# Optimization experiments

Measured on AMD Instinct MI355X. Metric: run time of the kernel, lower is better.

The kernel has to match this reference:

```python
"""Hybrid parallel-head-group backbone (4 layers) for a latent diffusion / flow-matching generator.

Each layer: adaLN-modulated RMSNorm -> ONE combined input projection whose columns are split among
three head groups (gated DeltaNet, windowed GQA with sink, HGRN2), all reading the same normalised input,
outputs concatenated -> ONE output projection -> gated residual; then adaLN-modulated RMSNorm ->
squared-ReLU MLP -> gated residual. Context tokens are an un-noised prefix passing through the same
weights (modulated by c_ctx), reading only context; latent tokens read context + latent.

Inputs:  x (BATCH, SEQ, D_MODEL), c (BATCH, D_MODEL), ctx (BATCH, CTX_LEN, D_MODEL), c_ctx (D_MODEL,),
         per-layer weights stacked over DEPTH.
Output:  (BATCH, SEQ, D_MODEL) latent stream after the final RMSNorm.
"""
import math
import jax
import jax.numpy as jnp
from jax import lax

D_MODEL = 1024
BATCH = 16
SEQ = 2048
DEPTH = 4

GRID_W = 64
CTX_LEN = 256
HEAD_DIM = 64
DN_HEADS = 4
DN_WIDTH = DN_HEADS * HEAD_DIM
DN_CHUNK = 64
CONV_W = 5
SWA_HEADS = 8
SWA_KV_HEADS = 2
SWA_GROUP = SWA_HEADS // SWA_KV_HEADS
SWA_WIDTH = SWA_HEADS * HEAD_DIM
SWA_KV_WIDTH = SWA_KV_HEADS * HEAD_DIM
WINDOW = 128
SWA_BLOCK = 128
ROPE_BASE = 10000.0
HG_HEADS = 4
HG_WIDTH = HG_HEADS * HEAD_DIM
HG_CHUNK = 64
D_MIX = DN_WIDTH + SWA_WIDTH + HG_WIDTH
D_FF = 4 * D_MODEL
N_MOD = 6
EPS = 1e-6
F32 = jnp.float32
IN_SIZES = (3 * DN_WIDTH, DN_WIDTH, 2 * DN_HEADS, 2 * DN_HEADS,
            SWA_WIDTH, SWA_KV_WIDTH, SWA_KV_WIDTH,
            HG_WIDTH, 2 * HG_WIDTH, HG_WIDTH, HG_WIDTH)
D_IN = 4 * DN_WIDTH + 4 * DN_HEADS + SWA_WIDTH + 2 * SWA_KV_WIDTH + 5 * HG_WIDTH


def rmsnorm(x, gain):
    xf = x.astype(F32)
    y = xf * lax.rsqrt(jnp.mean(xf * xf, axis=-1, keepdims=True) + EPS)
    return (y * gain.astype(F32)).astype(x.dtype)


def modulate(h, shift, scale):
    return h * (1 + scale) + shift


def to_heads(a, n):
    B, T, _ = a.shape
    return a.reshape(B, T, n, -1).transpose(0, 2, 1, 3)


def from_heads(a):
    B, H, T, d = a.shape
    return a.transpose(0, 2, 1, 3).reshape(B, T, H * d)


def l2norm(a):
    a = a.astype(F32)
    return a * lax.rsqrt(jnp.sum(a * a, axis=-1, keepdims=True) + EPS)


def head_norm_gate(o, gain, gate):
    o = o * lax.rsqrt(jnp.mean(o * o, axis=-1, keepdims=True) + EPS) * gain.astype(F32)
    return (from_heads(o) * jax.nn.silu(gate.astype(F32))).astype(gate.dtype)


def centred_conv(a, w):
    pad = CONV_W // 2
    return lax.conv_general_dilated(a, w[:, None, :], (1,), [(pad, pad)],
                                    dimension_numbers=('NWC', 'WIO', 'NWC'),
                                    feature_group_count=a.shape[-1])


def split_in(p):
    out, start = [], 0
    for size in IN_SIZES:
        out.append(p[..., start:start + size])
        start += size
    return out


def flip_t(a, d):
    return jnp.flip(a, axis=2) if d else a


def to_chunks(a, C):
    B, H, T = a.shape[:3]
    return jnp.moveaxis(a.reshape((B, H, T // C, C) + a.shape[3:]), 2, 0)


def from_chunks(a):
    a = jnp.moveaxis(a, 0, 2)
    return a.reshape(a.shape[:2] + (-1,) + a.shape[4:])


def axial_rope_tables(T):
    rows = T // GRID_W
    row = jnp.repeat(jnp.arange(rows), GRID_W).astype(F32)
    col = jnp.tile(jnp.arange(GRID_W), rows).astype(F32)
    half = HEAD_DIM // 2
    inv = ROPE_BASE ** (-jnp.arange(0, half, 2, dtype=F32) / half)
    ang = jnp.concatenate([row[:, None] * inv, col[:, None] * inv], axis=-1)
    return jnp.cos(ang), jnp.sin(ang)


def apply_rope(a, cos, sin):
    a1, a2 = a[..., :HEAD_DIM // 2], a[..., HEAD_DIM // 2:]
    return jnp.concatenate([a1 * cos - a2 * sin, a1 * sin + a2 * cos], axis=-1)


def gated_delta_scan(q, k, v, beta, g, S0):
    """Chunkwise gated delta rule S_t = a_t (I - b_t k_t k_t^T) S_{t-1} + b_t k_t v_t^T, o_t = S_t^T q_t.
    q,k,v (B,H,T,d) f32, beta/g (B,H,T) with g = log a_t, S0 (B,H,dk,dv). Returns o (B,H,T,dv), S_T."""
    C = DN_CHUNK
    tri = jnp.tril(jnp.ones((C, C), bool))
    strict = jnp.tril(jnp.ones((C, C), bool), -1)
    eye = jnp.eye(C, dtype=F32)

    def step(S, blk):
        qi, ki, vi, bi, gi = blk
        gc = jnp.cumsum(gi, axis=-1)
        decay = jnp.exp(jnp.where(tri, gc[..., :, None] - gc[..., None, :], -jnp.inf))
        kb = ki * bi[..., None]
        a = jnp.where(strict, jnp.einsum('bhid,bhjd->bhij', kb, ki) * decay, 0.0) + eye
        rhs = jnp.concatenate([vi * bi[..., None], kb * jnp.exp(gc)[..., None]], axis=-1)
        uw = lax.linalg.triangular_solve(a, rhs, left_side=True, lower=True, unit_diagonal=True)
        u, w = uw[..., :HEAD_DIM], uw[..., HEAD_DIM:]
        v_new = u - jnp.einsum('bhck,bhkv->bhcv', w, S)
        scores = jnp.einsum('bhid,bhjd->bhij', qi, ki) * decay
        o = (jnp.einsum('bhck,bhkv->bhcv', qi * jnp.exp(gc)[..., None], S)
             + jnp.einsum('bhij,bhjv->bhiv', scores, v_new))
        g_last = gc[..., -1:]
        S = (S * jnp.exp(g_last)[..., None]
             + jnp.einsum('bhck,bhcv->bhkv', ki * jnp.exp(g_last - gc)[..., None], v_new))
        return S, o

    S, o = lax.scan(step, S0, tuple(to_chunks(t, C) for t in (q, k, v, beta, g)))
    return from_chunks(o), S


def gla_scan(q, k, v, logf, S0):
    """Chunkwise HGRN2 recurrence S_t = diag(f_t) S_{t-1} + k_t v_t^T (k_t = 1 - f_t), o_t = S_t^T q_t.
    q,k,logf (B,H,T,dk), v (B,H,T,dv) f32, S0 (B,H,dk,dv)."""
    C = HG_CHUNK
    tri = jnp.tril(jnp.ones((C, C), bool))[:, :, None]

    def step(S, blk):
        qi, ki, vi, lfi = blk
        bc = jnp.cumsum(lfi, axis=2)
        decay = jnp.exp(jnp.where(tri, bc[:, :, :, None, :] - bc[:, :, None, :, :], -jnp.inf))
        scores = jnp.einsum('bhik,bhijk,bhjk->bhij', qi, decay, ki)
        o = (jnp.einsum('bhij,bhjv->bhiv', scores, vi)
             + jnp.einsum('bhck,bhkv->bhcv', qi * jnp.exp(bc), S))
        b_last = bc[:, :, -1:, :]
        S = (S * jnp.exp(b_last)[:, :, 0, :, None]
             + jnp.einsum('bhck,bhcv->bhkv', ki * jnp.exp(b_last - bc), vi))
        return S, o

    S, o = lax.scan(step, S0, tuple(to_chunks(t, C) for t in (q, k, v, logf)))
    return from_chunks(o), S


def deltanet_group(p_lat, p_ctx, conv_w, A_log, dt_bias, norm_g, need_ctx):
    def prep(qkv, a, b):
        qkv = jax.nn.silu(centred_conv(qkv, conv_w))
        q, k, v = jnp.split(qkv, 3, axis=-1)
        q = l2norm(to_heads(q, DN_HEADS)) * HEAD_DIM ** -0.5
        k = l2norm(to_heads(k, DN_HEADS))
        v = to_heads(v, DN_HEADS).astype(F32)
        B, T, _ = a.shape
        a = a.reshape(B, T, 2, DN_HEADS).astype(F32)
        g = -jnp.exp(A_log.astype(F32)) * jax.nn.softplus(a + dt_bias.astype(F32))
        beta = jax.nn.sigmoid(b.reshape(B, T, 2, DN_HEADS).astype(F32))
        return q, k, v, g.transpose(2, 0, 3, 1), beta.transpose(2, 0, 3, 1)

    qkv_l, gate_l, a_l, b_l = p_lat
    qkv_c, gate_c, a_c, b_c = p_ctx
    ql, kl, vl, gl, bl = prep(qkv_l, a_l, b_l)
    qc, kc, vc, gc, bc = prep(qkv_c, a_c, b_c)
    B, H = ql.shape[:2]
    o_l = jnp.zeros_like(vl)
    o_c = jnp.zeros_like(vc)
    for d in range(2):
        S0 = jnp.zeros((B, H, HEAD_DIM, HEAD_DIM), F32)
        oc, S_ctx = gated_delta_scan(flip_t(qc, d), flip_t(kc, d), flip_t(vc, d),
                                     flip_t(bc[d], d), flip_t(gc[d], d), S0)
        ol, _ = gated_delta_scan(flip_t(ql, d), flip_t(kl, d), flip_t(vl, d),
                                 flip_t(bl[d], d), flip_t(gl[d], d), S_ctx)
        o_l = o_l + flip_t(ol, d)
        o_c = o_c + flip_t(oc, d)
    y_l = head_norm_gate(o_l, norm_g, gate_l)
    y_c = head_norm_gate(o_c, norm_g, gate_c) if need_ctx else None
    return y_l, y_c


def swa_group(q_l, k_l, v_l, q_c, k_c, v_c, sink, cos, sin, need_ctx):
    B, T, _ = q_l.shape
    L = k_c.shape[1]
    nb, Bk = T // SWA_BLOCK, SWA_BLOCK
    scale = HEAD_DIM ** -0.5
    ql = apply_rope(to_heads(q_l, SWA_HEADS).astype(F32), cos, sin) * scale
    kl = apply_rope(to_heads(k_l, SWA_KV_HEADS).astype(F32), cos, sin)
    vl = to_heads(v_l, SWA_KV_HEADS).astype(F32)
    kc = to_heads(k_c, SWA_KV_HEADS).astype(F32)
    vc = to_heads(v_c, SWA_KV_HEADS).astype(F32)
    sink = sink.astype(F32).reshape(SWA_KV_HEADS, SWA_GROUP)
    qb = ql.reshape(B, SWA_KV_HEADS, SWA_GROUP, nb, Bk, HEAD_DIM)

    def band(a):
        ap = jnp.pad(a, ((0, 0), (0, 0), (Bk, Bk), (0, 0))).reshape(B, SWA_KV_HEADS, nb + 2, Bk, HEAD_DIM)
        return jnp.concatenate([ap[:, :, :-2], ap[:, :, 1:-1], ap[:, :, 2:]], axis=3)

    kb, vb = band(kl), band(vl)
    blk = jnp.arange(nb)[:, None]
    qpos = blk * Bk + jnp.arange(Bk)[None, :]
    kpos = (blk - 1) * Bk + jnp.arange(3 * Bk)[None, :]
    valid = ((jnp.abs(qpos[:, :, None] - kpos[:, None, :]) <= WINDOW)
             & (kpos[:, None, :] >= 0) & (kpos[:, None, :] < T))
    s_loc = jnp.where(valid, jnp.einsum('bhgnqd,bhnkd->bhgnqk', qb, kb), -jnp.inf)
    s_ctx = jnp.einsum('bhgnqd,bhld->bhgnql', qb, kc)
    s_sink = jnp.broadcast_to(sink[None, :, :, None, None, None], s_loc.shape[:-1] + (1,))
    p = jax.nn.softmax(jnp.concatenate([s_loc, s_ctx, s_sink], axis=-1), axis=-1)
    o = (jnp.einsum('bhgnqk,bhnkd->bhgnqd', p[..., :3 * Bk], vb)
         + jnp.einsum('bhgnql,bhld->bhgnqd', p[..., 3 * Bk:3 * Bk + L], vc))
    y_l = from_heads(o.reshape(B, SWA_HEADS, T, HEAD_DIM)).astype(q_l.dtype)
    y_c = None
    if need_ctx:
        qc = (to_heads(q_c, SWA_HEADS).astype(F32) * scale).reshape(B, SWA_KV_HEADS, SWA_GROUP, L, HEAD_DIM)
        s_cc = jnp.einsum('bhgld,bhmd->bhglm', qc, kc)
        s_sk = jnp.broadcast_to(sink[None, :, :, None, None], s_cc.shape[:-1] + (1,))
        pc = jax.nn.softmax(jnp.concatenate([s_cc, s_sk], axis=-1), axis=-1)
        oc = jnp.einsum('bhglm,bhmd->bhgld', pc[..., :L], vc)
        y_c = from_heads(oc.reshape(B, SWA_HEADS, L, HEAD_DIM)).astype(q_c.dtype)
    return y_l, y_c


def hgrn2_group(p_lat, p_ctx, lb, norm_g, need_ctx):
    lbh = lb.astype(F32).reshape(2, HG_HEADS, HEAD_DIM)

    def prep(q, f, i):
        B, T, _ = f.shape
        z = f.reshape(B, T, 2, HG_HEADS, HEAD_DIM).astype(F32)
        logf = jnp.logaddexp(jnp.log(lbh), jnp.log1p(-lbh) + jax.nn.log_sigmoid(z))
        k = (1 - lbh) * jax.nn.sigmoid(-z)
        perm = (2, 0, 3, 1, 4)
        return (to_heads(q, HG_HEADS).astype(F32), to_heads(i, HG_HEADS).astype(F32),
                k.transpose(perm), logf.transpose(perm))

    q_l, f_l, i_l, gate_l = p_lat
    q_c, f_c, i_c, gate_c = p_ctx
    ql, vl, kl, lfl = prep(q_l, f_l, i_l)
    qc, vc, kc, lfc = prep(q_c, f_c, i_c)
    B = ql.shape[0]
    o_l = jnp.zeros_like(vl)
    o_c = jnp.zeros_like(vc)
    for d in range(2):
        S0 = jnp.zeros((B, HG_HEADS, HEAD_DIM, HEAD_DIM), F32)
        oc, S_ctx = gla_scan(flip_t(qc, d), flip_t(kc[d], d), flip_t(vc, d), flip_t(lfc[d], d), S0)
        ol, _ = gla_scan(flip_t(ql, d), flip_t(kl[d], d), flip_t(vl, d), flip_t(lfl[d], d), S_ctx)
        o_l = o_l + flip_t(ol, d)
        o_c = o_c + flip_t(oc, d)
    y_l = head_norm_gate(o_l, norm_g, gate_l)
    y_c = head_norm_gate(o_c, norm_g, gate_c) if need_ctx else None
    return y_l, y_c


def mixer_layer(hl, hc, w_in, w_out, dn_conv, dn_A_log, dn_dt_bias, dn_norm, swa_sink,
                hg_lb, hg_norm, cos, sin, need_ctx):
    pl = split_in(hl @ w_in)
    pc = split_in(hc @ w_in)
    dn_l, dn_c = deltanet_group(pl[0:4], pc[0:4], dn_conv, dn_A_log, dn_dt_bias, dn_norm, need_ctx)
    sw_l, sw_c = swa_group(pl[4], pl[5], pl[6], pc[4], pc[5], pc[6], swa_sink, cos, sin, need_ctx)
    hg_l, hg_c = hgrn2_group(pl[7:11], pc[7:11], hg_lb, hg_norm, need_ctx)
    yl = jnp.concatenate([dn_l, sw_l, hg_l], axis=-1) @ w_out
    yc = jnp.concatenate([dn_c, sw_c, hg_c], axis=-1) @ w_out if need_ctx else None
    return yl, yc


def sqrelu_mlp(h, w1, w2):
    return jnp.square(jax.nn.relu(h @ w1)) @ w2


def setup_inputs(seed: int = 0) -> dict:
    key = jax.random.key(seed)
    ks = jax.random.split(key, 20)

    def nrm(k, shape, s):
        return jax.random.normal(k, shape, F32) * s

    dt = jnp.exp(jax.random.uniform(ks[11], (DEPTH, 2, DN_HEADS), F32, math.log(1e-3), math.log(1e-1)))
    return {
        'x': nrm(ks[0], (BATCH, SEQ, D_MODEL), 1.0),
        'c': nrm(ks[1], (BATCH, D_MODEL), 1.0),
        'ctx': nrm(ks[2], (BATCH, CTX_LEN, D_MODEL), 1.0),
        'c_ctx': nrm(ks[3], (D_MODEL,), 1.0),
        'w_ada': nrm(ks[4], (DEPTH, D_MODEL, N_MOD * D_MODEL), 0.5 * D_MODEL ** -0.5),
        'b_ada': nrm(ks[5], (DEPTH, N_MOD * D_MODEL), 0.01),
        'norm1': 1.0 + nrm(ks[6], (DEPTH, D_MODEL), 0.02),
        'norm2': 1.0 + nrm(ks[7], (DEPTH, D_MODEL), 0.02),
        'w_in': nrm(ks[8], (DEPTH, D_MODEL, D_IN), D_MODEL ** -0.5),
        'dn_conv': nrm(ks[9], (DEPTH, CONV_W, 3 * DN_WIDTH), CONV_W ** -0.5),
        'dn_A_log': jnp.log(jax.random.uniform(ks[10], (DEPTH, 2, DN_HEADS), F32, 1.0, 16.0)),
        'dn_dt_bias': dt + jnp.log(-jnp.expm1(-dt)),
        'dn_norm': 1.0 + nrm(ks[12], (DEPTH, HEAD_DIM), 0.02),
        'swa_sink': nrm(ks[13], (DEPTH, SWA_HEADS), 0.5),
        'hg_lb_logits': nrm(ks[14], (2, DEPTH, HG_WIDTH), 0.5),
        'hg_norm': 1.0 + nrm(ks[15], (DEPTH, HEAD_DIM), 0.02),
        'w_out': nrm(ks[16], (DEPTH, D_MIX, D_MODEL), D_MIX ** -0.5),
        'w_ff1': nrm(ks[17], (DEPTH, D_MODEL, D_FF), D_MODEL ** -0.5),
        'w_ff2': nrm(ks[18], (DEPTH, D_FF, D_MODEL), D_FF ** -0.5),
        'norm_f': 1.0 + nrm(ks[19], (D_MODEL,), 0.02),
    }


def reference(x, c, ctx, c_ctx, w_ada, b_ada, norm1, norm2, w_in, dn_conv, dn_A_log, dn_dt_bias,
              dn_norm, swa_sink, hg_lb_logits, hg_norm, w_out, w_ff1, w_ff2, norm_f):
    B, T, _ = x.shape
    cos, sin = axial_rope_tables(T)
    lb_all = jnp.cumsum(jax.nn.softmax(hg_lb_logits.astype(F32), axis=1), axis=1)
    lb_all = lb_all - lb_all[:, :1]
    xl, xc = x, ctx
    for l in range(DEPTH):
        need_ctx = l < DEPTH - 1
        ml = (jax.nn.silu(c) @ w_ada[l] + b_ada[l]).reshape(B, N_MOD, 1, D_MODEL)
        mc = (jax.nn.silu(c_ctx) @ w_ada[l] + b_ada[l]).reshape(1, N_MOD, 1, D_MODEL)
        hl = modulate(rmsnorm(xl, norm1[l]), ml[:, 0], ml[:, 1])
        hc = modulate(rmsnorm(xc, norm1[l]), mc[:, 0], mc[:, 1])
        yl, yc = mixer_layer(hl, hc, w_in[l], w_out[l], dn_conv[l], dn_A_log[l], dn_dt_bias[l],
                             dn_norm[l], swa_sink[l], lb_all[:, l], hg_norm[l], cos, sin, need_ctx)
        xl = xl + ml[:, 2] * yl
        xl = xl + ml[:, 5] * sqrelu_mlp(modulate(rmsnorm(xl, norm2[l]), ml[:, 3], ml[:, 4]), w_ff1[l], w_ff2[l])
        if need_ctx:
            xc = xc + mc[:, 2] * yc
            xc = xc + mc[:, 5] * sqrelu_mlp(modulate(rmsnorm(xc, norm2[l]), mc[:, 3], mc[:, 4]), w_ff1[l], w_ff2[l])
    return rmsnorm(xl, norm_f)
```

## Files before the change

kernel.hip:

```cpp
#include <hip/hip_runtime.h>
#include <hip/hip_cooperative_groups.h>
#include <cstdio>
#include <cstdint>
namespace cg = cooperative_groups;

__device__ __forceinline__ int lane_id_fresh() { unsigned m = ~0u; asm volatile("" : "+s"(m)); return (int)__builtin_amdgcn_mbcnt_hi(m, __builtin_amdgcn_mbcnt_lo(m, 0u)); }
namespace pg8 {
#define PG8_LAS __attribute__((address_space(3)))
typedef unsigned short bf16_t;
typedef short bf16x8 __attribute__((ext_vector_type(8)));
typedef float f32x4 __attribute__((ext_vector_type(4)));
typedef unsigned u32x4 __attribute__((ext_vector_type(4)));
constexpr int BM = 256, BK = 64, HALF = 128, HTB = HALF * BK * 2  , STAGE_BYTES = 8 * HTB, NXCD = 8, WGM = 8;

__host__ __device__ __forceinline__ int lds_byte(int r, int c) { const int st = (r >> 4) * 2 + (c >> 5), rr = r & 15, cc = c & 31, ob = rr * 64 + cc * 2; return st * 1024 + (ob ^ (((ob >> 9) & 1) << 5)); }
__host__ __device__ __forceinline__ void stage_rc(int b, int& R, int& C) { const int st = b / 1024, sb = b % 1024, swz = sb ^ (((sb >> 9) & 1) << 5); R = (st >> 1) * 16 + swz / 64; C = (st & 1) * 32 + (swz % 64) / 2; }
__host__ __device__ __forceinline__ int perm32(int rho) { const int n = rho >> 4, i = rho & 15; return 8 * (i >> 2) + 4 * n + (i & 3); }

struct Unit { int pm, pn; };
struct Gemm { const bf16_t* A; const bf16_t* Bt; int M, N, K; };

struct StaticOrder {
    int nM, nN, nwg, G, c;
    __host__ __device__ void init(int M, int N, int G_, int c_) { nM = M / BM; nN = N / BM; nwg = nM * nN; G = G_; c = c_; }
    __host__ __device__ bool next(int i, Unit& u) const {
        const long L = (long)i * G + c; if (L >= nwg) return false;
        int wgid = (int)L; { const int q = nwg / NXCD, r = nwg % NXCD, xcd = wgid % NXCD, off = wgid / NXCD; wgid = (xcd < r ? xcd * (q + 1) : r * (q + 1) + (xcd - r) * q) + off; }
        const int nig = WGM * nN, gid = wgid / nig, fm = gid * WGM, gsz = (nM - fm) < WGM ? (nM - fm) : WGM;
        u.pm = fm + ((wgid % nig) % gsz); u.pn = (wgid % nig) / gsz; return true;
    }
    __device__ __forceinline__ void a_ready(const Unit&) const {}
    __device__ __forceinline__ void done(const Unit&) const {}
};

struct Order2 {
    StaticOrder so; int lat;
    __host__ __device__ void init(int N, int G_, int c_, int lat_) { lat = lat_; so.init(lat_ ? 32768 : 36864, N, G_, c_); }
    __host__ __device__ bool next(int i, Unit& u) const { if (!so.next(i, u)) return false; if (lat) u.pm = (u.pm >> 3) * 9 + 1 + (u.pm & 7); return true; }
    __device__ __forceinline__ void a_ready(const Unit&) const {}
    __device__ __forceinline__ void done(const Unit&) const {}
};
__device__ __forceinline__ unsigned cvt_pk_bf16(float lo, float hi) { unsigned r; asm volatile("v_cvt_pk_bf16_f32 %0, %1, %2" : "=v"(r) : "v"(lo), "v"(hi)); return r; }

template <int ACT  > struct EpiBf16 {
    static constexpr bool PERM = true, AFTER_DRAIN = false;
    bf16_t* O; int ldc;
    __device__ __forceinline__ void operator()(const f32x4 (&acc)[2][2][4][2], const Unit& u, int wr, int wc, int fr, int fq) const {
        const int row0 = u.pm * BM + wr * 64 + fr; const int col0 = u.pn * BM + wc * 32 + 8 * fq;
#pragma unroll
        for (int ai = 0; ai < 2; ++ai)
#pragma unroll
            for (int m = 0; m < 4; ++m) { bf16_t* rowp = O + (size_t)(row0 + ai * HALF + m * 16) * ldc + col0;
#pragma unroll
                for (int bj = 0; bj < 2; ++bj) { f32x4 v0 = acc[ai][bj][m][0], v1 = acc[ai][bj][m][1];
                    if (ACT == 1) {
#pragma unroll
                        for (int e = 0; e < 4; ++e) { float a = fmaxf(v0[e], 0.f), b = fmaxf(v1[e], 0.f); v0[e] = a * a; v1[e] = b * b; } }
                    u32x4 w; w.x = cvt_pk_bf16(v0[0], v0[1]); w.y = cvt_pk_bf16(v0[2], v0[3]); w.z = cvt_pk_bf16(v1[0], v1[1]); w.w = cvt_pk_bf16(v1[2], v1[3]);
                    *(u32x4*)(rowp + bj * HALF) = w; } }
    }
};
struct EpiRes {
    static constexpr bool PERM = false, AFTER_DRAIN = false;
    float* Xl; float* Xc; const float* gates;
    __device__ __forceinline__ void operator()(const f32x4 (&acc)[2][2][4][2], const Unit& u, int wr, int wc, int fr, int fq) const {
        const int b = u.pm / 9, tt = u.pm - b * 9;
        float* base = (tt == 0) ? Xc + ((size_t)(b * 256) << 10) : Xl + ((size_t)(b * 2048 + (tt - 1) * 256) << 10);
        const float* g = gates + (size_t)((tt == 0) ? 16 : b) * 6144;
        const int col0 = u.pn * BM + wc * 32 + 4 * fq;
        float* rp0 = base + ((size_t)(wr * 64 + fr) << 10) + col0;
#pragma unroll
        for (int bj = 0; bj < 2; ++bj)
#pragma unroll
            for (int n = 0; n < 2; ++n) { const f32x4 gvv = *(const f32x4*)(g + col0 + bj * HALF + n * 16);
#pragma unroll
                for (int ai = 0; ai < 2; ++ai) {
#pragma unroll
                    for (int m = 0; m < 4; ++m) { f32x4* pp = (f32x4*)(rp0 + (size_t)(ai * HALF + m * 16) * 1024 + bj * HALF + n * 16); f32x4 xv = *pp; xv = xv + gvv * acc[ai][bj][m][n]; *pp = xv; }
                    asm volatile("" ::: "memory"); } }
    }
};
template <class Epi, class Sched, bool ALIGN_EPI = false, bool SP2 = false>
__device__ __forceinline__ void gemm_phase(PG8_LAS unsigned char* lds, const Gemm g, const Sched& S, const Epi& E, const int wvs) {
    const int tid = wvs * 64 + lane_id_fresh(); const int wid = __builtin_amdgcn_readfirstlane(tid >> 6), lane = tid & 63, wr = wid >> 2, wc = wid & 3, fr = lane & 15, fq = lane >> 4;
    const int K = g.K, nt = K / BK;
    unsigned voffA[2], voffB[2];
#pragma unroll
    for (int i = 0; i < 2; ++i) { int R, C; stage_rc(tid * 16 + i * 8192, R, C); const int Rb = Epi::PERM ? ((R & ~31) + perm32(R & 31)) : R;
        voffA[i] = (unsigned)(R * K + C) * 2u; voffB[i] = (unsigned)(Rb * K + C) * 2u; }
    const size_t kstep = (size_t)(BK * 2);
    const size_t hstep = (size_t)HALF * K * 2;
    const size_t tstep = 2 * hstep;
    const unsigned ldsw = (unsigned)wid * 1024u;
    const int aoff = lds_byte(wr * 64 + fr, fq * 8), boff = lds_byte(wc * 32 + fr, fq * 8);
#define PG8_SA(b, h) (((b) * 2 + (h)) * HTB)
#define PG8_SB(b, h) ((4 + (b) * 2 + (h)) * HTB)
#define PG8_STAGE(bufoff, gbase, voff) do { _Pragma("unroll") for (int _i = 0; _i < 2; ++_i) \
        __builtin_amdgcn_global_load_lds((const unsigned*)((const char*)(gbase) + (voff)[_i]), (PG8_LAS unsigned*)(lds + (bufoff) + ldsw + _i * 8192), 16, 0, 0); } while (0)
#define PG8_LDA(dst, b, h) do { _Pragma("unroll") for (int m = 0; m < 4; ++m) _Pragma("unroll") for (int k = 0; k < 2; ++k) dst[m][k] = *(const PG8_LAS bf16x8*)(lds + PG8_SA(b, h) + aoff + m * 2048 + k * 1024); } while (0)
#define PG8_LDB(dst, b, h) do { _Pragma("unroll") for (int n = 0; n < 2; ++n) _Pragma("unroll") for (int k = 0; k < 2; ++k) dst[n][k] = *(const PG8_LAS bf16x8*)(lds + PG8_SB(b, h) + boff + n * 2048 + k * 1024); } while (0)
#define PG8_MMA(ai, bj, At, Bt) do { __builtin_amdgcn_s_setprio(1); _Pragma("unroll") for (int m = 0; m < 4; ++m) _Pragma("unroll") for (int n = 0; n < 2; ++n) _Pragma("unroll") for (int k = 0; k < 2; ++k) \
        acc[ai][bj][m][n] = __builtin_amdgcn_mfma_f32_16x16x32_bf16(Bt[n][k], At[m][k], acc[ai][bj][m][n], 0, 0, 0); __builtin_amdgcn_s_setprio(0); } while (0)
#define PG8_WAIT_V(n) asm volatile("s_waitcnt vmcnt(" #n ")" ::: "memory")
#define PG8_WAIT_L(n) asm volatile("s_waitcnt lgkmcnt(" #n ")" ::: "memory")
#define PG8_BAR __builtin_amdgcn_s_barrier()
#define PG8_SCHED __builtin_amdgcn_sched_barrier(0)
    Unit cur, nxt; int ui = 0;
    if (!S.next(0, cur)) return;
    f32x4 acc[2][2][4][2];
#pragma unroll
    for (int a = 0; a < 2; ++a)
#pragma unroll
        for (int b = 0; b < 2; ++b)
#pragma unroll
            for (int m = 0; m < 4; ++m)
#pragma unroll
                for (int n = 0; n < 2; ++n) acc[a][b][m][n] = (f32x4){0.f, 0.f, 0.f, 0.f};
    bf16x8 At[4][2], B0[2][2], B1[2][2];
    const char* cA = (const char*)g.A + (size_t)cur.pm * tstep; const char* cB = (const char*)g.Bt + (size_t)cur.pn * tstep;
    S.a_ready(cur);
    if constexpr (SP2) {
        PG8_STAGE(PG8_SB(0, 0), cB, voffB); PG8_STAGE(PG8_SB(0, 1), cB + hstep, voffB); PG8_STAGE(PG8_SA(0, 0), cA, voffA); PG8_STAGE(PG8_SA(0, 1), cA + hstep, voffA);
        if (wr == 1) PG8_BAR;
        PG8_WAIT_V(2); PG8_BAR;
        PG8_STAGE(PG8_SB(1, 0), cB + kstep, voffB); PG8_STAGE(PG8_SA(1, 0), cA + kstep, voffA); PG8_STAGE(PG8_SB(1, 1), cB + hstep + kstep, voffB);
        PG8_WAIT_V(6); PG8_BAR;
    } else {
        PG8_STAGE(PG8_SB(0, 0), cB, voffB); PG8_STAGE(PG8_SA(0, 0), cA, voffA); PG8_STAGE(PG8_SB(0, 1), cB + hstep, voffB); PG8_STAGE(PG8_SA(0, 1), cA + hstep, voffA);
        if (wr == 1) PG8_BAR;
        PG8_WAIT_V(4); PG8_BAR;
        PG8_STAGE(PG8_SB(1, 0), cB + kstep, voffB); PG8_STAGE(PG8_SA(1, 0), cA + kstep, voffA); PG8_STAGE(PG8_SB(1, 1), cB + hstep + kstep, voffB);
        PG8_WAIT_V(6); PG8_BAR;
    }
    for (;;) {
        const bool has_next = S.next(ui + 1, nxt);
        const char* nA = has_next ? (const char*)g.A + (size_t)nxt.pm * tstep : cA; const char* nB = has_next ? (const char*)g.Bt + (size_t)nxt.pn * tstep : cB;
        for (int t = 0; t < nt; t += 2) {
            const bool last = (t == nt - 2);
            const char* a1 = cA + (size_t)(t + 1) * kstep;
            const char* a2 = last ? nA : cA + (size_t)(t + 2) * kstep; const char* b2 = last ? nB : cB + (size_t)(t + 2) * kstep;
            const char* a3 = a2 + kstep; const char* b3 = b2 + kstep;
            if (last && has_next) S.a_ready(nxt);
            if constexpr (SP2) {
            PG8_LDB(B0, 0, 0); PG8_LDB(B1, 0, 1); PG8_SCHED; PG8_LDA(At, 0, 0); PG8_STAGE(PG8_SA(1, 1), a1 + hstep, voffA);
            PG8_WAIT_V(8); PG8_WAIT_L(0); PG8_BAR; PG8_MMA(0, 0, At, B0); PG8_MMA(0, 1, At, B1); PG8_BAR; PG8_SCHED;
            PG8_LDA(At, 0, 1); PG8_STAGE(PG8_SB(0, 0), b2, voffB); PG8_STAGE(PG8_SB(0, 1), b2 + hstep, voffB); PG8_STAGE(PG8_SA(0, 0), a2, voffA);
            PG8_WAIT_V(8); PG8_WAIT_L(0); PG8_BAR; PG8_MMA(1, 0, At, B0); PG8_MMA(1, 1, At, B1); PG8_BAR; PG8_SCHED;
            PG8_LDB(B0, 1, 0); PG8_LDB(B1, 1, 1); PG8_SCHED; PG8_LDA(At, 1, 0); PG8_STAGE(PG8_SA(0, 1), a2 + hstep, voffA);
            PG8_WAIT_V(8); PG8_WAIT_L(0); PG8_BAR; PG8_MMA(0, 0, At, B0); PG8_MMA(0, 1, At, B1); PG8_BAR; PG8_SCHED;
            PG8_LDA(At, 1, 1); PG8_STAGE(PG8_SB(1, 0), b3, voffB); PG8_STAGE(PG8_SB(1, 1), b3 + hstep, voffB); PG8_STAGE(PG8_SA(1, 0), a3, voffA);
            PG8_WAIT_V(8); PG8_WAIT_L(0); PG8_BAR; PG8_MMA(1, 0, At, B0); PG8_MMA(1, 1, At, B1); PG8_BAR; PG8_SCHED;
            } else {
            PG8_LDB(B0, 0, 0); PG8_SCHED; PG8_LDA(At, 0, 0); PG8_STAGE(PG8_SA(1, 1), a1 + hstep, voffA);
            PG8_WAIT_L(8); PG8_BAR; PG8_WAIT_L(0); PG8_MMA(0, 0, At, B0); PG8_BAR; PG8_SCHED;
            PG8_LDB(B1, 0, 1); PG8_STAGE(PG8_SB(0, 0), b2, voffB);
            PG8_BAR; PG8_WAIT_L(0); PG8_MMA(0, 1, At, B1); PG8_BAR;
            PG8_LDA(At, 0, 1); PG8_STAGE(PG8_SA(0, 0), a2, voffA);
            PG8_BAR; PG8_WAIT_L(0); PG8_MMA(1, 0, At, B0); PG8_BAR; PG8_SCHED;
            PG8_STAGE(PG8_SB(0, 1), b2 + hstep, voffB);
            PG8_WAIT_V(6); PG8_BAR; PG8_MMA(1, 1, At, B1); PG8_BAR;
            PG8_LDB(B0, 1, 0); PG8_SCHED; PG8_LDA(At, 1, 0); PG8_STAGE(PG8_SA(0, 1), a2 + hstep, voffA);
            PG8_WAIT_L(8); PG8_BAR; PG8_WAIT_L(0); PG8_MMA(0, 0, At, B0); PG8_BAR; PG8_SCHED;
            PG8_LDB(B1, 1, 1); PG8_STAGE(PG8_SB(1, 0), b3, voffB);
            PG8_BAR; PG8_WAIT_L(0); PG8_MMA(0, 1, At, B1); PG8_BAR;
            PG8_LDA(At, 1, 1); PG8_STAGE(PG8_SA(1, 0), a3, voffA);
            PG8_BAR; PG8_WAIT_L(0); PG8_MMA(1, 0, At, B0); PG8_BAR; PG8_SCHED;
            PG8_STAGE(PG8_SB(1, 1), b3 + hstep, voffB);
            PG8_WAIT_V(6); PG8_BAR; PG8_MMA(1, 1, At, B1); PG8_BAR;
            }
        }
        if constexpr (ALIGN_EPI) { if (wr == 0) PG8_BAR; }
        if constexpr (!Epi::AFTER_DRAIN) { E(acc, cur, wr, wc, fr, fq); S.done(cur); }
        if (!has_next) break;
#pragma unroll
        for (int a = 0; a < 2; ++a)
#pragma unroll
            for (int b = 0; b < 2; ++b)
#pragma unroll
                for (int m = 0; m < 4; ++m)
#pragma unroll
                    for (int n = 0; n < 2; ++n) acc[a][b][m][n] = (f32x4){0.f, 0.f, 0.f, 0.f};
        cur = nxt; cA = nA; cB = nB; ++ui;
        if constexpr (ALIGN_EPI) { if (wr == 1) PG8_BAR; }
    }
    PG8_WAIT_V(0);
    if constexpr (!ALIGN_EPI) { if (wr == 0) PG8_BAR; }
    PG8_BAR;
    if constexpr (Epi::AFTER_DRAIN) { E.fused(acc, cur, wr, wc, fr, fq, lds, wid, lane); S.done(cur); }
#undef PG8_SA
#undef PG8_SB
#undef PG8_STAGE
#undef PG8_LDA
#undef PG8_LDB
#undef PG8_MMA
#undef PG8_WAIT_V
#undef PG8_WAIT_L
#undef PG8_BAR
#undef PG8_SCHED
}
}

constexpr int D = 1024, BATCH = 16, SEQ = 2048, CTX = 256, DEPTH = 4;
constexpr int TPB = CTX + SEQ;
constexpr int M = BATCH * TPB;
constexpr int DIN = 3088, NP = 3072, DFF = 4096;
constexpr int PC_DNQ = 0, PC_DNG = 768, PC_SQ = 1024, PC_SK = 1536, PC_SV = 1664, PC_HQ = 1792, PC_HF = 2048, PC_HI = 2560, PC_HG = 2816;
constexpr float EPS = 1e-6f;
constexpr size_t MiB = 1u << 20;
constexpr size_t WS_CTL = 0, WS_MODS = 1 * MiB, WS_ROPE = 3 * MiB, WS_LB = 3 * MiB + 512 * 1024, WS_AB = 4 * MiB;
constexpr size_t WS_WIN = 7 * MiB, WS_WOUT = 13 * MiB, WS_W1 = 15 * MiB, WS_W2 = 23 * MiB, WS_XC = 32 * MiB, WS_HY = 48 * MiB, WS_P = 120 * MiB;
constexpr size_t WS_OD = WS_P + 216 * MiB, WS_END = WS_P + 288 * MiB;
constexpr int LDS_BYTES = 147456;
constexpr int NWAVES = 8, NTHR = 512;

#define LAS __attribute__((address_space(3)))
typedef unsigned short bf16_t;
typedef float f32x4 __attribute__((ext_vector_type(4)));
typedef short bf16x8 __attribute__((ext_vector_type(8)));
typedef short s16x4 __attribute__((ext_vector_type(4)));
typedef unsigned u32x4 __attribute__((ext_vector_type(4)));
typedef unsigned u32x2 __attribute__((ext_vector_type(2)));

struct Params {
    const float *x, *c, *ctx, *c_ctx, *w_ada, *b_ada, *norm1, *norm2, *w_in, *dn_conv, *dn_A_log, *dn_dt_bias, *dn_norm, *swa_sink, *hg_lb, *hg_norm, *w_out, *w_ff1, *w_ff2, *norm_f;
    float* out; unsigned char* ws;
};

__device__ __forceinline__ float bflo(unsigned u) { return __uint_as_float(u << 16); }
__device__ __forceinline__ float bfhi(unsigned u) { return __uint_as_float(u & 0xffff0000u); }
__device__ __forceinline__ unsigned pk2(float lo, float hi) { return pg8::cvt_pk_bf16(lo, hi); }
__device__ __forceinline__ bf16_t bf1(float f) { unsigned u = __float_as_uint(f); u += 0x7fffu + ((u >> 16) & 1u); return (bf16_t)(u >> 16); }
__device__ __forceinline__ float siluf(float v) { return v / (1.f + __expf(-v)); }
__device__ __forceinline__ float sigmf(float v) { return 1.f / (1.f + __expf(-v)); }
__device__ __forceinline__ float wave_sum(float v) {
#pragma unroll
    for (int o = 1; o < 64; o <<= 1) v += __shfl_xor(v, o);
    return v;
}
template <int CTRL> __device__ __forceinline__ float dpp(float x) { return __builtin_bit_cast(float, __builtin_amdgcn_mov_dpp(__builtin_bit_cast(int, x), CTRL, 0xf, 0xf, true)); }
constexpr int XOR1 = 0xB1, XOR2 = 0x4E, XOR7 = 0x141;
__device__ __forceinline__ float sum8(float v) { v += dpp<XOR1>(v); v += dpp<XOR2>(v); v += dpp<XOR7>(v); return v; }
__device__ __forceinline__ float xrow16_max(float x) {
    auto s = __builtin_amdgcn_permlane16_swap(__float_as_uint(x), __float_as_uint(x), false, false);
    x = fmaxf(__uint_as_float(s[0]), __uint_as_float(s[1]));
    auto t = __builtin_amdgcn_permlane32_swap(__float_as_uint(x), __float_as_uint(x), false, false);
    return fmaxf(__uint_as_float(t[0]), __uint_as_float(t[1]));
}
__device__ __forceinline__ float xrow16_sum(float x) {
    auto s = __builtin_amdgcn_permlane16_swap(__float_as_uint(x), __float_as_uint(x), false, false);
    x = __uint_as_float(s[0]) + __uint_as_float(s[1]);
    auto t = __builtin_amdgcn_permlane32_swap(__float_as_uint(x), __float_as_uint(x), false, false);
    return __uint_as_float(t[0]) + __uint_as_float(t[1]);
}
__device__ __forceinline__ const float* xrow_c(const float* Xl, const float* Xc, int r) { const int b = r / TPB, t = r - b * TPB; return t < CTX ? Xc + ((size_t)(b * CTX + t) << 10) : Xl + ((size_t)(b * SEQ + t - CTX) << 10); }
__device__ __forceinline__ int cidx(int r) { const int b = r / TPB, t = r - b * TPB; return t < CTX ? 16 : b; }

__device__ __forceinline__ void phase_prologue(const Params& p, LAS unsigned char* lds, const int wvs) {
    const int tid = wvs * 64 + lane_id_fresh(); const int lane = tid & 63, w = tid >> 6;
    float* mods = (float*)(p.ws + WS_MODS);
    LAS float* sc = (LAS float*)lds;
    LAS float* red = (LAS float*)(lds + 81920);
    for (int idx = tid; idx < 17 * 1024; idx += NTHR) { const int ci = idx >> 10, k = idx & 1023; const float v = ci < 16 ? p.c[ci * 1024 + k] : p.c_ctx[k]; sc[k * 20 + ci] = v / (1.f + expf(-v)); }
    __syncthreads();
    for (int it = blockIdx.x; it < DEPTH * 96; it += gridDim.x) {
        const int l = it / 96, cgp = it - l * 96, col = cgp * 64 + lane;
        float acc[17];
#pragma unroll
        for (int i = 0; i < 17; ++i) acc[i] = 0.f;
        const float* wp = p.w_ada + ((size_t)l * 1024 + w * 128) * 6144 + col;
#pragma unroll 8
        for (int kk = 0; kk < 128; ++kk) {
            const float wv = wp[(size_t)kk * 6144];
            const LAS f32x4* s4 = (const LAS f32x4*)(sc + (w * 128 + kk) * 20);
            const f32x4 s0 = s4[0], s1 = s4[1], s2 = s4[2], s3 = s4[3]; const float s16 = sc[(w * 128 + kk) * 20 + 16];
#pragma unroll
            for (int e = 0; e < 4; ++e) { acc[e] += wv * s0[e]; acc[4 + e] += wv * s1[e]; acc[8 + e] += wv * s2[e]; acc[12 + e] += wv * s3[e]; }
            acc[16] += wv * s16;
        }
#pragma unroll
        for (int i = 0; i < 17; ++i) red[(w * 17 + i) * 64 + lane] = acc[i];
        __syncthreads();
        for (int idx = tid; idx < 17 * 64; idx += NTHR) { const int i = idx >> 6, cl = idx & 63; float s = 0.f;
#pragma unroll
            for (int ww = 0; ww < 8; ++ww) s += red[(ww * 17 + i) * 64 + cl];
            mods[((size_t)l * 17 + i) * 6144 + cgp * 64 + cl] = s + p.b_ada[l * 6144 + cgp * 64 + cl]; }
        __syncthreads();
    }
    const int gt = blockIdx.x * NTHR + tid, GT = gridDim.x * NTHR;
    { float* rc = (float*)(p.ws + WS_ROPE); float* rs = rc + 2048 * 32;
      for (int idx = gt; idx < 2048 * 32; idx += GT) { const int t = idx >> 5, d = idx & 31; const float pos = (float)(d < 16 ? (t >> 6) : (t & 63));
          const float inv = expf(-(float)(d & 15) * (9.210340371976184f / 16.f)); const float ang = pos * inv; rc[idx] = cosf(ang); rs[idx] = sinf(ang); } }
    { float* LB = (float*)(p.ws + WS_LB);
      for (int idx = gt; idx < 2 * 256; idx += GT) { const int d = idx >> 8, cc = idx & 255; float v[DEPTH]; float mx = -1e30f;
#pragma unroll
          for (int l = 0; l < DEPTH; ++l) { v[l] = p.hg_lb[(d * DEPTH + l) * 256 + cc]; mx = fmaxf(mx, v[l]); }
          float s = 0.f;
#pragma unroll
          for (int l = 0; l < DEPTH; ++l) { v[l] = expf(v[l] - mx); s += v[l]; }
          float cum = 0.f;
#pragma unroll
          for (int l = 0; l < DEPTH; ++l) { if (l > 0) cum += v[l] / s; LB[(d * DEPTH + l) * 256 + cc] = cum; } } }
    { const f32x4* src = (const f32x4*)p.x; f32x4* dst = (f32x4*)p.out; for (int i = gt; i < BATCH * SEQ * D / 4; i += GT) dst[i] = src[i];
      const f32x4* s2 = (const f32x4*)p.ctx; f32x4* d2 = (f32x4*)(p.ws + WS_XC); for (int i = gt; i < BATCH * CTX * D / 4; i += GT) d2[i] = s2[i]; }
}

__device__ __forceinline__ void transpose_item(const float* W, int K, int ldw, int scol0, bf16_t* WT, int n0, int k0, LAS float* scr, int lane) {
#pragma unroll 8
    for (int i = 0; i < 32; ++i) { const int kk = 2 * i + (lane >> 5); scr[kk * 33 + (lane & 31)] = W[(size_t)(k0 + kk) * ldw + scol0 + (lane & 31)]; }
    asm volatile("s_waitcnt lgkmcnt(0)" ::: "memory");
    const int c = lane & 7;
#pragma unroll
    for (int j = 0; j < 4; ++j) { const int n = (lane >> 3) + 8 * j; const LAS float* s = scr + (8 * c) * 33 + n;
        u32x4 o; o.x = pk2(s[0 * 33], s[1 * 33]); o.y = pk2(s[2 * 33], s[3 * 33]); o.z = pk2(s[4 * 33], s[5 * 33]); o.w = pk2(s[6 * 33], s[7 * 33]);
        *(u32x4*)(WT + (size_t)(n0 + n) * K + k0 + 8 * c) = o; }
    asm volatile("s_waitcnt lgkmcnt(0)" ::: "memory");
}

template <bool FIRST> __device__ __forceinline__ void phase_norm(const Params& p, int l, LAS unsigned char* lds, const int wvs) {
    const int tid = wvs * 64 + lane_id_fresh(); const int lane = tid & 63, w = tid >> 6;
    const int gw = blockIdx.x * NWAVES + w, NGW = gridDim.x * NWAVES;
    const float* mods = (const float*)(p.ws + WS_MODS);
    LAS float* wab = (LAS float*)lds;
    if (FIRST) {
        LAS float* scr = (LAS float*)(lds + 65536 + w * 8704);
        constexpr int I_IN = 16 * 96, I_OUT = 16 * 32, I_1 = 16 * 128, I_2 = 64 * 32;
        for (int it = gw; it < I_IN + I_OUT + I_1 + I_2; it += NGW) {
            int r = it;
            if (r < I_IN) { const int kb = r / 96, nb = r - kb * 96; const int n0 = nb * 32; transpose_item(p.w_in + (size_t)l * D * DIN, D, DIN, n0 + (n0 >= 1024 ? 16 : 0), (bf16_t*)(p.ws + WS_WIN), n0, kb * 64, scr, lane); continue; }
            r -= I_IN;
            if (r < I_OUT) { const int kb = r / 32, nb = r - kb * 32; transpose_item(p.w_out + (size_t)l * D * D, D, D, nb * 32, (bf16_t*)(p.ws + WS_WOUT), nb * 32, kb * 64, scr, lane); continue; }
            r -= I_OUT;
            if (r < I_1) { const int kb = r / 128, nb = r - kb * 128; transpose_item(p.w_ff1 + (size_t)l * D * DFF, D, DFF, nb * 32, (bf16_t*)(p.ws + WS_W1), nb * 32, kb * 64, scr, lane); continue; }
            r -= I_1;
            { const int kb = r / 32, nb = r - kb * 32; transpose_item(p.w_ff2 + (size_t)l * DFF * D, DFF, D, nb * 32, (bf16_t*)(p.ws + WS_W2), nb * 32, kb * 64, scr, lane); }
        }
        const float* wi = p.w_in + (size_t)l * D * DIN + 1024;
        for (int idx = tid; idx < 4096; idx += NTHR) { const int k = idx >> 2, j4 = (idx & 3) * 4; const f32x4 v = *(const f32x4*)(wi + (size_t)k * DIN + j4);
#pragma unroll
            for (int e = 0; e < 4; ++e) wab[(j4 + e) * 1024 + k] = v[e]; }
        __syncthreads();
    }
    const float* nw = (FIRST ? p.norm1 : p.norm2) + l * D;
    bf16_t* H = (bf16_t*)(p.ws + WS_HY);
    float* AB = (float*)(p.ws + WS_AB);
    const float* Xc = (const float*)(p.ws + WS_XC);
    for (int r = gw; r < M; r += NGW) {
        if (!FIRST && l == DEPTH - 1 && (r % TPB) < CTX) continue;
        const f32x4* xr = (const f32x4*)xrow_c(p.out, Xc, r) + lane;
        f32x4 v[4]; float ss = 0.f;
#pragma unroll
        for (int j = 0; j < 4; ++j) { v[j] = xr[64 * j]; ss += (v[j][0] * v[j][0] + v[j][1] * v[j][1]) + (v[j][2] * v[j][2] + v[j][3] * v[j][3]); }
        const float rstd = rsqrtf(wave_sum(ss) * (1.f / D) + EPS);
        const float* md = mods + ((size_t)l * 17 + cidx(r)) * 6144 + (FIRST ? 0 : 3 * 1024);
        float acc[16];
#pragma unroll
        for (int o = 0; o < 16; ++o) acc[o] = 0.f;
        u32x2* hp = (u32x2*)(H + (size_t)r * D) + lane;
#pragma unroll
        for (int j = 0; j < 4; ++j) { const int k = 4 * (lane + 64 * j);
            const f32x4 g = *(const f32x4*)(nw + k), sh = *(const f32x4*)(md + k), sl = *(const f32x4*)(md + 1024 + k);
            f32x4 h;
#pragma unroll
            for (int e = 0; e < 4; ++e) h[e] = (v[j][e] * rstd * g[e]) * (1.f + sl[e]) + sh[e];
            u32x2 o2; o2.x = pk2(h[0], h[1]); o2.y = pk2(h[2], h[3]); hp[64 * j] = o2;
            if (FIRST) {
#pragma unroll
                for (int o = 0; o < 16; ++o) { const f32x4 wv = *(const LAS f32x4*)(wab + o * 1024 + k); acc[o] += (h[0] * wv[0] + h[1] * wv[1]) + (h[2] * wv[2] + h[3] * wv[3]); }
            }
        }
        if (FIRST) { float outv = 0.f;
#pragma unroll
            for (int o = 0; o < 16; ++o) { const float s = wave_sum(acc[o]); if (lane == o) outv = s; }
            if (lane < 16) AB[(size_t)r * 16 + lane] = outv; }
    }
}

constexpr int SST = 68;
constexpr int HST = 72;
__device__ __forceinline__ bf16x8 ldA_perm(const LAS bf16_t* base, int row, int s, int fq) {
    const LAS bf16_t* ap = base + row * HST + s * 32 + fq * 4; const u32x2 lo = *(const LAS u32x2*)ap, hi = *(const LAS u32x2*)(ap + 16);
    u32x4 av; av[0] = lo[0]; av[1] = lo[1]; av[2] = hi[0]; av[3] = hi[1]; return __builtin_bit_cast(bf16x8, av);
}
__device__ __forceinline__ bf16x8 packB(const f32x4& a, const f32x4& b) {
    u32x4 pb; pb[0] = bf1(a[0]) | ((unsigned)bf1(a[1]) << 16); pb[1] = bf1(a[2]) | ((unsigned)bf1(a[3]) << 16); pb[2] = bf1(b[0]) | ((unsigned)bf1(b[1]) << 16); pb[3] = bf1(b[2]) | ((unsigned)bf1(b[3]) << 16);
    return __builtin_bit_cast(bf16x8, pb);
}
__device__ __forceinline__ void dn_seq(const Params& p, int l, int s, LAS unsigned char* lds, const int wvs) {
    const int tid = wvs * 64 + lane_id_fresh(); const int lane = tid & 63;
    const int b = s >> 3, h = (s >> 1) & 3, d = s & 1;
    LAS float* qs = (LAS float*)lds; LAS float* ks = qs + 64 * SST; LAS float* vs = ks + 64 * SST;
    LAS bf16_t* QH = (LAS bf16_t*)(vs + 64 * SST); LAS bf16_t* KH = QH + 64 * HST; LAS bf16_t* KTT = KH + 64 * HST; LAS bf16_t* LM = KTT + 64 * HST; LAS bf16_t* SCM = LM + 64 * HST; LAS bf16_t* OB = SCM + 64 * HST;
    LAS float* LF = (LAS float*)(OB + 64 * HST);
    LAS bf16_t* DI = (LAS bf16_t*)(LF + 4 * 16 * 17);
    LAS float* GC = (LAS float*)(DI + 4 * 16 * 24); LAS float* EG = GC + 64; LAS float* BETA = EG + 64; LAS float* GL = BETA + 64;
    const bf16_t* P = (const bf16_t*)(p.ws + WS_P);
    const float* AB = (const float*)(p.ws + WS_AB);
    bf16_t* OD = (bf16_t*)(p.ws + WS_OD) + (size_t)d * M * 512 + h * 64;
    const float* cw = p.dn_conv + (size_t)l * 5 * 768;
    const float nA = -expf(p.dn_A_log[(l * 2 + d) * 4 + h]); const float dtb = p.dn_dt_bias[(l * 2 + d) * 4 + h];
    const int fr = lane & 15, fq = lane >> 4;
    const int V = wvs & 3, half = wvs >> 2;
    const f32x4 zero4 = (f32x4){0.f, 0.f, 0.f, 0.f};
    constexpr int RST = 200;
    LAS bf16_t* RAW = KTT;
    const int c4 = tid % 48, tg = tid / 48;
    float wc[5][4];
    { const int ch = c4 * 4, pcol = (ch >> 6) * 256 + h * 64 + (ch & 63);
#pragma unroll
      for (int t = 0; t < 5; ++t) { const f32x4 w4 = *(const f32x4*)(cw + t * 768 + pcol); wc[t][0] = w4[0]; wc[t][1] = w4[1]; wc[t][2] = w4[2]; wc[t][3] = w4[3]; } }
    LAS float* cdst = ((c4 >> 4) == 0 ? qs : ((c4 >> 4) == 1 ? ks : vs)) + (c4 & 15) * 4;
    u32x4 praw[4]; float pa = 0.f, pb_ = 0.f;
    { const int nc0 = d == 0 ? 0 : 3; const int base0 = b * TPB + nc0 * 64, lo0 = b * TPB, hi0 = b * TPB + CTX;
#pragma unroll
      for (int k = 0; k < 4; ++k) { const int q = tid + NTHR * k; const int rr = q / 24, pc = q - rr * 24; const int r = base0 - 2 + rr;
          praw[k] = (q < 68 * 24 && r >= lo0 && r < hi0) ? *(const u32x4*)(P + (size_t)r * NP + (pc >> 3) * 256 + h * 64 + (pc & 7) * 8) : (u32x4){0u, 0u, 0u, 0u}; }
      if (wvs == 0) { const int r = base0 + (d ? 63 - lane : lane); pa = AB[(size_t)r * 16 + d * 4 + h]; pb_ = AB[(size_t)r * 16 + 8 + d * 4 + h]; } }
    f32x4 Sacc[4];
#pragma unroll
    for (int T = 0; T < 4; ++T) Sacc[T] = zero4;
    for (int ci = 0; ci < 36; ++ci) {
        const int nc = d == 0 ? ci : (ci < 4 ? 3 - ci : 39 - ci);
        const int base = b * TPB + nc * 64, seg_lo = b * TPB + (nc < 4 ? 0 : CTX), seg_hi = b * TPB + (nc < 4 ? CTX : TPB);
#pragma unroll
        for (int k = 0; k < 4; ++k) { const int q = tid + NTHR * k; if (q < 68 * 24) { const int rr = q / 24, pc = q - rr * 24; *(LAS u32x4*)(RAW + rr * RST + pc * 8) = praw[k]; } }
        const float a_in = pa, b_in = pb_;
        if (ci + 1 < 36) { const int c2 = ci + 1; const int nc2 = d == 0 ? c2 : (c2 < 4 ? 3 - c2 : 39 - c2);
            const int base2 = b * TPB + nc2 * 64, lo2 = b * TPB + (nc2 < 4 ? 0 : CTX), hi2 = b * TPB + (nc2 < 4 ? CTX : TPB);
#pragma unroll
            for (int k = 0; k < 4; ++k) { const int q = tid + NTHR * k; const int rr = q / 24, pc = q - rr * 24; const int r = base2 - 2 + rr;
                praw[k] = (q < 68 * 24 && r >= lo2 && r < hi2) ? *(const u32x4*)(P + (size_t)r * NP + (pc >> 3) * 256 + h * 64 + (pc & 7) * 8) : (u32x4){0u, 0u, 0u, 0u}; }
            if (wvs == 0) { const int r = base2 + (d ? 63 - lane : lane); pa = AB[(size_t)r * 16 + d * 4 + h]; pb_ = AB[(size_t)r * 16 + 8 + d * 4 + h]; } }
        __syncthreads();
        if (tid < 480) {
#pragma unroll
            for (int m = 0; m < 7; ++m) { const int pp = tg + 10 * m; if (pp < 64) { float a0 = 0.f, a1 = 0.f, a2 = 0.f, a3 = 0.f;
#pragma unroll
                for (int t = 0; t < 5; ++t) { const u32x2 raw = *(const LAS u32x2*)(RAW + (pp + t) * RST + c4 * 4);
                    a0 += bflo(raw[0]) * wc[t][0]; a1 += bfhi(raw[0]) * wc[t][1]; a2 += bflo(raw[1]) * wc[t][2]; a3 += bfhi(raw[1]) * wc[t][3]; }
                f32x4 o; o[0] = a0 / (1.f + __expf(-a0)); o[1] = a1 / (1.f + __expf(-a1)); o[2] = a2 / (1.f + __expf(-a2)); o[3] = a3 / (1.f + __expf(-a3));
                const int pq = d ? 63 - pp : pp; *(LAS f32x4*)(cdst + pq * SST) = o; } } }
        if (wvs == 0) { const float ai = a_in, bi = b_in;
            const float xs = ai + dtb; const float sp = xs > 20.f ? xs : log1pf(expf(xs)); float x = nA * sp;
#pragma unroll
            for (int o = 1; o < 64; o <<= 1) { const float y = __shfl_up(x, o); if (lane >= o) x += y; }
            GC[lane] = x; EG[lane] = __expf(x); BETA[lane] = 1.f / (1.f + expf(-bi)); if (lane == 63) { GL[0] = x; GL[1] = __expf(x); } }
        __syncthreads();
        { const int t = tid >> 3, part = tid & 7;
          const f32x4 q0 = *(const LAS f32x4*)(qs + t * SST + part * 8), q1 = *(const LAS f32x4*)(qs + t * SST + part * 8 + 4);
          const f32x4 k0 = *(const LAS f32x4*)(ks + t * SST + part * 8), k1 = *(const LAS f32x4*)(ks + t * SST + part * 8 + 4);
          float sq = (q0[0] * q0[0] + q0[1] * q0[1]) + (q0[2] * q0[2] + q0[3] * q0[3]) + (q1[0] * q1[0] + q1[1] * q1[1]) + (q1[2] * q1[2] + q1[3] * q1[3]);
          float sk = (k0[0] * k0[0] + k0[1] * k0[1]) + (k0[2] * k0[2] + k0[3] * k0[3]) + (k1[0] * k1[0] + k1[1] * k1[1]) + (k1[2] * k1[2] + k1[3] * k1[3]);
          sq = sum8(sq); sk = sum8(sk);
          const float rq = rsqrtf(sq + EPS) * 0.125f, rk = rsqrtf(sk + EPS), ekt = __expf(GL[0] - GC[t]);
          u32x4 qo, ko;
          qo[0] = pk2(q0[0] * rq, q0[1] * rq); qo[1] = pk2(q0[2] * rq, q0[3] * rq); qo[2] = pk2(q1[0] * rq, q1[1] * rq); qo[3] = pk2(q1[2] * rq, q1[3] * rq);
          ko[0] = pk2(k0[0] * rk, k0[1] * rk); ko[1] = pk2(k0[2] * rk, k0[3] * rk); ko[2] = pk2(k1[0] * rk, k1[1] * rk); ko[3] = pk2(k1[2] * rk, k1[3] * rk);
          *(LAS u32x4*)(QH + t * HST + part * 8) = qo; *(LAS u32x4*)(KH + t * HST + part * 8) = ko;
          const float rke = rk * ekt;
#pragma unroll
          for (int e = 0; e < 4; ++e) { KTT[(part * 8 + e) * HST + t] = bf1(k0[e] * rke); KTT[(part * 8 + 4 + e) * HST + t] = bf1(k1[e] * rke); } }
        __syncthreads();
        { const int I = wvs >> 1;
#pragma unroll
          for (int jj = 0; jj < 2; ++jj) { const int J = 2 * (wvs & 1) + jj; f32x4 ckk = zero4, cqk = zero4;
#pragma unroll
              for (int kk = 0; kk < 2; ++kk) { const bf16x8 Ak = *(const LAS bf16x8*)(KH + (I * 16 + fr) * HST + kk * 32 + fq * 8), Aq = *(const LAS bf16x8*)(QH + (I * 16 + fr) * HST + kk * 32 + fq * 8);
                  const bf16x8 B = *(const LAS bf16x8*)(KH + (J * 16 + fr) * HST + kk * 32 + fq * 8);
                  ckk = __builtin_amdgcn_mfma_f32_16x16x32_bf16(Ak, B, ckk, 0, 0, 0); cqk = __builtin_amdgcn_mfma_f32_16x16x32_bf16(Aq, B, cqk, 0, 0, 0); }
              const int j = J * 16 + fr; const float gj = GC[j];
#pragma unroll
              for (int r = 0; r < 4; ++r) { const int i = I * 16 + fq * 4 + r; const float dec = __expf(fminf(GC[i] - gj, 0.f));
                  const float lv = j < i ? BETA[i] * ckk[r] * dec : 0.f, sv = j <= i ? cqk[r] * dec : 0.f;
                  LM[i * HST + j] = bf1(lv); SCM[i * HST + j] = bf1(sv); if (I == J) LF[(I * 16 + fq * 4 + r) * 17 + fr] = lv; } } }
        __syncthreads();
        if (wvs == 0) { const int I = lane >> 4, c = lane & 15; float x[16];
#pragma unroll
            for (int i = 0; i < 16; ++i) { float acc = (i == c) ? 1.f : 0.f;
#pragma unroll
                for (int j = 0; j < i; ++j) acc -= LF[(I * 16 + i) * 17 + j] * x[j];
                x[i] = acc; DI[(I * 16 + i) * 24 + c] = bf1(acc); } }
        f32x4 R[4], QS[2];
        { bf16x8 Bs[2];
#pragma unroll
          for (int s2 = 0; s2 < 2; ++s2) Bs[s2] = packB(Sacc[2 * s2], Sacc[2 * s2 + 1]);
#pragma unroll
          for (int I = 0; I < 4; ++I) { f32x4 c = zero4;
#pragma unroll
              for (int s2 = 0; s2 < 2; ++s2) c = __builtin_amdgcn_mfma_f32_16x16x32_bf16(ldA_perm(KH, I * 16 + fr, s2, fq), Bs[s2], c, 0, 0, 0);
#pragma unroll
              for (int r = 0; r < 4; ++r) { const int i = I * 16 + fq * 4 + r; R[I][r] = BETA[i] * (vs[i * SST + V * 16 + fr] - EG[i] * c[r]); } }
#pragma unroll
          for (int ii = 0; ii < 2; ++ii) { const int I = 2 * half + ii; f32x4 c = zero4;
#pragma unroll
              for (int s2 = 0; s2 < 2; ++s2) c = __builtin_amdgcn_mfma_f32_16x16x32_bf16(ldA_perm(QH, I * 16 + fr, s2, fq), Bs[s2], c, 0, 0, 0);
              QS[ii] = c; } }
        __syncthreads();
        bf16x8 Bx0, Bx1;
        { bf16x8 AD[4];
#pragma unroll
          for (int I = 0; I < 4; ++I) { const u32x2 lo = *(const LAS u32x2*)(DI + (I * 16 + fr) * 24 + fq * 4); u32x4 av; av[0] = lo[0]; av[1] = lo[1]; av[2] = 0u; av[3] = 0u; AD[I] = __builtin_bit_cast(bf16x8, av); }
          const f32x4 X0 = __builtin_amdgcn_mfma_f32_16x16x32_bf16(AD[0], packB(R[0], zero4), zero4, 0, 0, 0);
          f32x4 T1 = __builtin_amdgcn_mfma_f32_16x16x32_bf16(ldA_perm(LM, 16 + fr, 0, fq), packB(X0, zero4), zero4, 0, 0, 0);
          const f32x4 X1 = __builtin_amdgcn_mfma_f32_16x16x32_bf16(AD[1], packB(R[1] - T1, zero4), zero4, 0, 0, 0);
          Bx0 = packB(X0, X1);
          f32x4 T2 = __builtin_amdgcn_mfma_f32_16x16x32_bf16(ldA_perm(LM, 32 + fr, 0, fq), Bx0, zero4, 0, 0, 0);
          const f32x4 X2 = __builtin_amdgcn_mfma_f32_16x16x32_bf16(AD[2], packB(R[2] - T2, zero4), zero4, 0, 0, 0);
          f32x4 T3 = __builtin_amdgcn_mfma_f32_16x16x32_bf16(ldA_perm(LM, 48 + fr, 0, fq), Bx0, zero4, 0, 0, 0);
          T3 = __builtin_amdgcn_mfma_f32_16x16x32_bf16(ldA_perm(LM, 48 + fr, 1, fq), packB(X2, zero4), T3, 0, 0, 0);
          const f32x4 X3 = __builtin_amdgcn_mfma_f32_16x16x32_bf16(AD[3], packB(R[3] - T3, zero4), zero4, 0, 0, 0);
          Bx1 = packB(X2, X3); }
#pragma unroll
        for (int ii = 0; ii < 2; ++ii) { const int I = 2 * half + ii; f32x4 c;
#pragma unroll
            for (int r = 0; r < 4; ++r) c[r] = EG[I * 16 + fq * 4 + r] * QS[ii][r];
            c = __builtin_amdgcn_mfma_f32_16x16x32_bf16(ldA_perm(SCM, I * 16 + fr, 0, fq), Bx0, c, 0, 0, 0);
            c = __builtin_amdgcn_mfma_f32_16x16x32_bf16(ldA_perm(SCM, I * 16 + fr, 1, fq), Bx1, c, 0, 0, 0);
#pragma unroll
            for (int r = 0; r < 4; ++r) OB[(I * 16 + fq * 4 + r) * HST + V * 16 + fr] = bf1(c[r]); }
        { const float egl = GL[1];
#pragma unroll
          for (int T = 0; T < 4; ++T) { f32x4 c = Sacc[T] * egl;
              c = __builtin_amdgcn_mfma_f32_16x16x32_bf16(ldA_perm(KTT, T * 16 + fr, 0, fq), Bx0, c, 0, 0, 0);
              c = __builtin_amdgcn_mfma_f32_16x16x32_bf16(ldA_perm(KTT, T * 16 + fr, 1, fq), Bx1, c, 0, 0, 0);
              Sacc[T] = c; } }
        __syncthreads();
#pragma unroll
        for (int it = 0; it < 4; ++it) { const int idx = tid + NTHR * it; const int i = idx >> 5, c2 = (idx & 31) * 2; const int row = base + (d ? 63 - i : i);
            *(unsigned*)(OD + (size_t)row * 512 + c2) = *(const LAS unsigned*)(OB + i * HST + c2); }
    }
    __syncthreads();
}

__device__ __forceinline__ void hg_seq(const Params& p, int l, int s, LAS unsigned char* lds, const int wvs) {
    const int tid = wvs * 64 + lane_id_fresh(); const int lane = tid & 63;
    const int b = s >> 3, h = (s >> 1) & 3, d = s & 1;
    LAS bf16_t* QT = (LAS bf16_t*)lds; LAS bf16_t* KT = QT + 64 * HST; LAS bf16_t* QP = KT + 64 * HST; LAS bf16_t* KTT = QP + 64 * HST; LAS bf16_t* VT = KTT + 64 * HST; LAS bf16_t* SC = VT + 64 * HST;
    LAS float* GS = (LAS float*)(SC + 64 * HST); LAS float* MID = GS + 512; LAS float* BLS = MID + 64; LAS float* EBL = BLS + 64; LAS bf16_t* OB = (LAS bf16_t*)(EBL + 64);
    const bf16_t* P = (const bf16_t*)(p.ws + WS_P);
    bf16_t* OD = (bf16_t*)(p.ws + WS_OD) + (size_t)d * M * 512 + 256 + h * 64;
    const int kx = tid & 63, g = tid >> 6;
    const float lb = ((const float*)(p.ws + WS_LB))[(d * DEPTH + l) * 256 + h * 64 + kx];
    const int fr = lane & 15, fq = lane >> 4;
    const int V = wvs & 3, half = wvs >> 2;
    f32x4 Sacc[4];
#pragma unroll
    for (int T = 0; T < 4; ++T) Sacc[T] = (f32x4){0.f, 0.f, 0.f, 0.f};
    unsigned short rq[8], rz[8], rv[8];
    { const int nc = d == 0 ? 0 : 3; const int base = b * TPB + nc * 64;
#pragma unroll
      for (int e = 0; e < 8; ++e) { const int t = g * 8 + e; const int pp = d ? 63 - t : t; const bf16_t* rp = P + (size_t)(base + pp) * NP + h * 64 + kx;
          rq[e] = rp[PC_HQ]; rz[e] = rp[PC_HF + d * 256]; rv[e] = rp[PC_HI]; } }
    for (int ci = 0; ci < 36; ++ci) {
        const int nc = d == 0 ? ci : (ci < 4 ? 3 - ci : 39 - ci);
        const int base = b * TPB + nc * 64;
        float qv[8], kv[8], bc[8]; float run = 0.f;
#pragma unroll
        for (int e = 0; e < 8; ++e) { const float z = bflo(rz[e]); const float sg = 1.f / (1.f + __expf(-z)); const float f = lb + (1.f - lb) * sg;
            run += __logf(f); bc[e] = run; kv[e] = (1.f - lb) * (1.f - sg); qv[e] = bflo(rq[e]); }
        GS[g * 64 + kx] = run;
#pragma unroll
        for (int e = 0; e < 8; ++e) VT[kx * HST + g * 8 + e] = rv[e];
        __syncthreads();
        { float off = 0.f;
#pragma unroll
          for (int gg = 0; gg < 7; ++gg) { const float x = GS[gg * 64 + kx]; off += (gg < g) ? x : 0.f; }
#pragma unroll
          for (int e = 0; e < 8; ++e) bc[e] += off; }
        if (g == 3) MID[kx] = bc[7];
        if (g == 7) { BLS[kx] = bc[7]; EBL[kx] = __expf(bc[7]); }
        if (ci + 1 < 36) { const int c2 = ci + 1; const int nc2 = d == 0 ? c2 : (c2 < 4 ? 3 - c2 : 39 - c2); const int base2 = b * TPB + nc2 * 64;
#pragma unroll
            for (int e = 0; e < 8; ++e) { const int t = g * 8 + e; const int pp = d ? 63 - t : t; const bf16_t* rp = P + (size_t)(base2 + pp) * NP + h * 64 + kx;
                rq[e] = rp[PC_HQ]; rz[e] = rp[PC_HF + d * 256]; rv[e] = rp[PC_HI]; } }
        __syncthreads();
        { const float mid = MID[kx], bl = BLS[kx];
#pragma unroll
          for (int e = 0; e < 8; ++e) { const int t = g * 8 + e; const float E = fminf(fmaxf(bc[e] - mid, -80.f), 80.f);
              const float eq = __expf(E), ek = __expf(-E);
              QT[t * HST + kx] = bf1(qv[e] * eq); KT[t * HST + kx] = bf1(kv[e] * ek);
              QP[t * HST + kx] = bf1(qv[e] * __expf(bc[e])); KTT[kx * HST + t] = bf1(kv[e] * __expf(bl - bc[e])); } }
        __syncthreads();
        { const int I = wvs >> 1;
#pragma unroll
          for (int jj = 0; jj < 2; ++jj) { const int J = 2 * (wvs & 1) + jj; f32x4 c = (f32x4){0.f, 0.f, 0.f, 0.f};
#pragma unroll
              for (int kk = 0; kk < 2; ++kk) { const bf16x8 A = *(const LAS bf16x8*)(QT + (I * 16 + fr) * HST + kk * 32 + fq * 8); const bf16x8 B = *(const LAS bf16x8*)(KT + (J * 16 + fr) * HST + kk * 32 + fq * 8);
                  c = __builtin_amdgcn_mfma_f32_16x16x32_bf16(A, B, c, 0, 0, 0); }
#pragma unroll
              for (int r = 0; r < 4; ++r) { const int i = I * 16 + fq * 4 + r, j = J * 16 + fr; SC[i * HST + j] = bf1(j <= i ? c[r] : 0.f); } } }
        __syncthreads();
        { bf16x8 Bs[2];
#pragma unroll
          for (int s2 = 0; s2 < 2; ++s2) { u32x4 pb; pb[0] = bf1(Sacc[2 * s2][0]) | ((unsigned)bf1(Sacc[2 * s2][1]) << 16); pb[1] = bf1(Sacc[2 * s2][2]) | ((unsigned)bf1(Sacc[2 * s2][3]) << 16); pb[2] = bf1(Sacc[2 * s2 + 1][0]) | ((unsigned)bf1(Sacc[2 * s2 + 1][1]) << 16); pb[3] = bf1(Sacc[2 * s2 + 1][2]) | ((unsigned)bf1(Sacc[2 * s2 + 1][3]) << 16); Bs[s2] = __builtin_bit_cast(bf16x8, pb); }
          bf16x8 Bv[2];
#pragma unroll
          for (int s2 = 0; s2 < 2; ++s2) Bv[s2] = *(const LAS bf16x8*)(VT + (V * 16 + fr) * HST + s2 * 32 + fq * 8);
#pragma unroll
          for (int ii = 0; ii < 2; ++ii) { const int I = 2 * half + ii; f32x4 o = (f32x4){0.f, 0.f, 0.f, 0.f};
#pragma unroll
              for (int s2 = 0; s2 < 2; ++s2) { const LAS bf16_t* ap = QP + (I * 16 + fr) * HST + s2 * 32 + fq * 4; const u32x2 lo = *(const LAS u32x2*)ap, hi = *(const LAS u32x2*)(ap + 16);
                  u32x4 av; av[0] = lo[0]; av[1] = lo[1]; av[2] = hi[0]; av[3] = hi[1];
                  o = __builtin_amdgcn_mfma_f32_16x16x32_bf16(__builtin_bit_cast(bf16x8, av), Bs[s2], o, 0, 0, 0); }
#pragma unroll
              for (int s2 = 0; s2 < 2; ++s2) { const bf16x8 A = *(const LAS bf16x8*)(SC + (I * 16 + fr) * HST + s2 * 32 + fq * 8); o = __builtin_amdgcn_mfma_f32_16x16x32_bf16(A, Bv[s2], o, 0, 0, 0); }
#pragma unroll
              for (int r = 0; r < 4; ++r) { const int i = I * 16 + fq * 4 + r; OB[i * HST + V * 16 + fr] = bf1(o[r]); } }
#pragma unroll
          for (int T = 0; T < 4; ++T) { f32x4 c;
#pragma unroll
              for (int r = 0; r < 4; ++r) c[r] = Sacc[T][r] * EBL[T * 16 + fq * 4 + r];
#pragma unroll
              for (int s2 = 0; s2 < 2; ++s2) { const bf16x8 A = *(const LAS bf16x8*)(KTT + (T * 16 + fr) * HST + s2 * 32 + fq * 8); c = __builtin_amdgcn_mfma_f32_16x16x32_bf16(A, Bv[s2], c, 0, 0, 0); }
              Sacc[T] = c; } }
        __syncthreads();
#pragma unroll
        for (int it = 0; it < 4; ++it) { const int idx = tid + NTHR * it; const int i = idx >> 5, c2 = (idx & 31) * 2; const int row = base + (d ? 63 - i : i);
            *(unsigned*)(OD + (size_t)row * 512 + c2) = *(const LAS unsigned*)(OB + i * HST + c2); }
    }
}

constexpr int KST = 72, VST = 136;
__device__ __forceinline__ void swa_unit(const Params& p, int l, int unit, LAS unsigned char* lds, const int wvs) {
    const int tid = wvs * 64 + lane_id_fresh(); const int lane = tid & 63, w = tid >> 6;
    const int b = unit / 36, rem = unit - b * 36, kvh = rem / 18, qb = rem - kvh * 18;
    const bool qctx = qb < 2;
    const bf16_t* P = (const bf16_t*)(p.ws + WS_P);
    const float* rc = (const float*)(p.ws + WS_ROPE); const float* rs = rc + 2048 * 32;
    bf16_t* Y = (bf16_t*)(p.ws + WS_HY);
    LAS bf16_t* Ks = (LAS bf16_t*)lds; LAS bf16_t* Vt = Ks + 128 * KST;
    const int hh = w >> 1, qhalf = w & 1, head = kvh * 4 + hh;
    const int fr = lane & 15, fq = lane >> 4;
    const int rowq0 = b * TPB + qb * 128 + qhalf * 64;
    bf16x8 qf[4][2];
#pragma unroll
    for (int qt = 0; qt < 4; ++qt) {
        const int row = rowq0 + qt * 16 + fr; const bf16_t* qp = P + (size_t)row * NP + PC_SQ + head * 64 + fq * 8;
        const u32x4 r1 = *(const u32x4*)qp, r2 = *(const u32x4*)(qp + 32);
        float a1[8], a2[8];
#pragma unroll
        for (int e = 0; e < 4; ++e) { a1[2 * e] = bflo(r1[e]); a1[2 * e + 1] = bfhi(r1[e]); a2[2 * e] = bflo(r2[e]); a2[2 * e + 1] = bfhi(r2[e]); }
        if (!qctx) { const int t = (qb - 2) * 128 + qhalf * 64 + qt * 16 + fr; const float* cp = rc + t * 32 + fq * 8; const float* sp = rs + t * 32 + fq * 8;
#pragma unroll
            for (int e = 0; e < 8; ++e) { const float cs = cp[e], sn = sp[e]; const float o1 = a1[e] * cs - a2[e] * sn, o2 = a1[e] * sn + a2[e] * cs; a1[e] = o1; a2[e] = o2; } }
        u32x4 o1, o2;
#pragma unroll
        for (int e = 0; e < 4; ++e) { o1[e] = pk2(a1[2 * e] * 0.125f, a1[2 * e + 1] * 0.125f); o2[e] = pk2(a2[2 * e] * 0.125f, a2[2 * e + 1] * 0.125f); }
        qf[qt][0] = __builtin_bit_cast(bf16x8, o1); qf[qt][1] = __builtin_bit_cast(bf16x8, o2);
    }
    const float sink = p.swa_sink[l * 8 + head];
    float mrun[4], lrun[4]; f32x4 O[4][4];
#pragma unroll
    for (int qt = 0; qt < 4; ++qt) { mrun[qt] = sink; lrun[qt] = 1.f;
#pragma unroll
        for (int dv = 0; dv < 4; ++dv) O[qt][dv] = (f32x4){0.f, 0.f, 0.f, 0.f}; }
    for (int ki = 0; ki < 5; ++ki) {
        int blk, rel; bool valid, local;
        if (qctx) { blk = ki; valid = ki < 2; local = false; rel = 0; }
        else if (ki < 3) { blk = qb - 1 + ki; valid = blk >= 2 && blk <= 17; local = true; rel = ki - 1; }
        else { blk = ki - 3; valid = true; local = false; rel = 0; }
        if (!valid) continue;
        const int rowk0 = b * TPB + blk * 128;
        {
            const int key = tid >> 2, g = tid & 3; const bf16_t* kp = P + (size_t)(rowk0 + key) * NP + PC_SK + kvh * 64 + g * 8;
            const u32x4 r1 = *(const u32x4*)kp, r2 = *(const u32x4*)(kp + 32);
            u32x4 o1 = r1, o2 = r2;
            if (local) { float a1[8], a2[8];
#pragma unroll
                for (int e = 0; e < 4; ++e) { a1[2 * e] = bflo(r1[e]); a1[2 * e + 1] = bfhi(r1[e]); a2[2 * e] = bflo(r2[e]); a2[2 * e + 1] = bfhi(r2[e]); }
                const int t = (blk - 2) * 128 + key; const float* cp = rc + t * 32 + g * 8; const float* sp = rs + t * 32 + g * 8;
#pragma unroll
                for (int e = 0; e < 8; ++e) { const float cs = cp[e], sn = sp[e]; const float x1 = a1[e] * cs - a2[e] * sn, x2 = a1[e] * sn + a2[e] * cs; a1[e] = x1; a2[e] = x2; }
#pragma unroll
                for (int e = 0; e < 4; ++e) { o1[e] = pk2(a1[2 * e], a1[2 * e + 1]); o2[e] = pk2(a2[2 * e], a2[2 * e + 1]); } }
            *(LAS u32x4*)(Ks + key * KST + g * 8) = o1; *(LAS u32x4*)(Ks + key * KST + 32 + g * 8) = o2;
#pragma unroll
            for (int it = 0; it < 2; ++it) { const int idx = tid + NTHR * it; const int vk = idx >> 3, vg = idx & 7;
                const u32x4 rv = *(const u32x4*)(P + (size_t)(rowk0 + vk) * NP + PC_SV + kvh * 64 + vg * 8);
#pragma unroll
                for (int e = 0; e < 4; ++e) { Vt[(vg * 8 + 2 * e) * VST + vk] = (bf16_t)(rv[e] & 0xffffu); Vt[(vg * 8 + 2 * e + 1) * VST + vk] = (bf16_t)(rv[e] >> 16); } }
        }
        __syncthreads();
#pragma unroll
        for (int qt = 0; qt < 4; ++qt) {
            f32x4 Sx[8];
#pragma unroll
            for (int kt = 0; kt < 8; ++kt) { Sx[kt] = (f32x4){0.f, 0.f, 0.f, 0.f};
#pragma unroll
                for (int kk = 0; kk < 2; ++kk) { const bf16x8 A = *(const LAS bf16x8*)(Ks + (kt * 16 + fr) * KST + kk * 32 + fq * 8);
                    Sx[kt] = __builtin_amdgcn_mfma_f32_16x16x32_bf16(A, qf[qt][kk], Sx[kt], 0, 0, 0); } }
            if (rel != 0) { int qi = qhalf * 64 + qt * 16 + fr; asm volatile("" : "+v"(qi));
#pragma unroll
                for (int kt = 0; kt < 8; ++kt)
#pragma unroll
                    for (int j = 0; j < 4; ++j) { const int kx = kt * 16 + fq * 4 + j; const bool ok = rel < 0 ? (kx >= qi) : (kx <= qi); if (!ok) Sx[kt][j] = -1e30f; } }
            float mx = -1e30f;
#pragma unroll
            for (int kt = 0; kt < 8; ++kt) mx = fmaxf(mx, fmaxf(fmaxf(Sx[kt][0], Sx[kt][1]), fmaxf(Sx[kt][2], Sx[kt][3])));
            mx = xrow16_max(mx);
            const float mnew = fmaxf(mrun[qt], mx); const float alpha = __expf(mrun[qt] - mnew); mrun[qt] = mnew;
            float rsum = 0.f;
#pragma unroll
            for (int kt = 0; kt < 8; ++kt)
#pragma unroll
                for (int j = 0; j < 4; ++j) { const float e = __expf(Sx[kt][j] - mnew); Sx[kt][j] = e; rsum += e; }
            rsum = xrow16_sum(rsum);
            lrun[qt] = lrun[qt] * alpha + rsum;
#pragma unroll
            for (int dv = 0; dv < 4; ++dv) O[qt][dv] = O[qt][dv] * alpha;
#pragma unroll
            for (int ks2 = 0; ks2 < 4; ++ks2) {
                u32x4 pb; pb[0] = pk2(Sx[2 * ks2][0], Sx[2 * ks2][1]); pb[1] = pk2(Sx[2 * ks2][2], Sx[2 * ks2][3]); pb[2] = pk2(Sx[2 * ks2 + 1][0], Sx[2 * ks2 + 1][1]); pb[3] = pk2(Sx[2 * ks2 + 1][2], Sx[2 * ks2 + 1][3]);
                const bf16x8 Bp = __builtin_bit_cast(bf16x8, pb);
#pragma unroll
                for (int dv = 0; dv < 4; ++dv) { const LAS bf16_t* vp = Vt + (dv * 16 + fr) * VST + ks2 * 32 + fq * 4;
                    const u32x2 lo = *(const LAS u32x2*)vp, hi = *(const LAS u32x2*)(vp + 16);
                    u32x4 av; av[0] = lo[0]; av[1] = lo[1]; av[2] = hi[0]; av[3] = hi[1];
                    O[qt][dv] = __builtin_amdgcn_mfma_f32_16x16x32_bf16(__builtin_bit_cast(bf16x8, av), Bp, O[qt][dv], 0, 0, 0); }
            }
        }
        __syncthreads();
    }
#pragma unroll
    for (int qt = 0; qt < 4; ++qt) { const float inv = 1.f / lrun[qt]; const int row = rowq0 + qt * 16 + fr;
#pragma unroll
        for (int dv = 0; dv < 4; ++dv) { u32x2 o2; o2[0] = pk2(O[qt][dv][0] * inv, O[qt][dv][1] * inv); o2[1] = pk2(O[qt][dv][2] * inv, O[qt][dv][3] * inv);
            *(u32x2*)(Y + (size_t)row * D + 256 + head * 64 + dv * 16 + fq * 4) = o2; } }
}

__device__ __forceinline__ void phase_mixers(const Params& p, int l, LAS unsigned char* lds, const int wvs) {
    for (int s = blockIdx.x; s < 256; s += gridDim.x) { if (s < 128) dn_seq(p, l, s, lds, wvs); else hg_seq(p, l, s - 128, lds, wvs); }
    unsigned* ctr = (unsigned*)(p.ws + WS_CTL) + 64 * (1 + l);
    LAS int* su = (LAS int*)(lds + 140 * 1024);
    for (;;) {
        __syncthreads();
        if (wvs == 0 && lane_id_fresh() == 0) su[0] = (int)atomicAdd(ctr, 1u);
        __syncthreads();
        const int unit = su[0];
        if (unit >= 576) break;
        swa_unit(p, l, unit, lds, wvs);
    }
}

__device__ __forceinline__ void phase_finalize(const Params& p, int l, const int wvs) {
    const int tid = wvs * 64 + lane_id_fresh(); const int lane = tid & 63, w = tid >> 6;
    const int gw = blockIdx.x * NWAVES + w, NGW = gridDim.x * NWAVES;
    const bf16_t* P = (const bf16_t*)(p.ws + WS_P);
    const bf16_t* OD0 = (const bf16_t*)(p.ws + WS_OD); const bf16_t* OD1 = OD0 + (size_t)M * 512;
    bf16_t* Y = (bf16_t*)(p.ws + WS_HY);
    const int seg = lane >> 3, d0 = (lane & 7) * 8;
    const int hd = seg & 3; const bool isdn = seg < 4;
    const float* gain = (isdn ? p.dn_norm : p.hg_norm) + l * 64 + d0;
    const f32x4 g0 = *(const f32x4*)gain, g1 = *(const f32x4*)(gain + 4);
    const int ocol = (isdn ? 0 : 256) + hd * 64 + d0, gcol = (isdn ? PC_DNG : PC_HG) + hd * 64 + d0, ycol = (isdn ? 0 : 768) + hd * 64 + d0;
    for (int r = gw; r < M; r += NGW) {
        const u32x4 a = *(const u32x4*)(OD0 + (size_t)r * 512 + ocol), bq = *(const u32x4*)(OD1 + (size_t)r * 512 + ocol), gt = *(const u32x4*)(P + (size_t)r * NP + gcol);
        float o[8]; float ss = 0.f;
#pragma unroll
        for (int e = 0; e < 4; ++e) { o[2 * e] = bflo(a[e]) + bflo(bq[e]); o[2 * e + 1] = bfhi(a[e]) + bfhi(bq[e]); ss += o[2 * e] * o[2 * e] + o[2 * e + 1] * o[2 * e + 1]; }
        ss = sum8(ss);
        const float rms = rsqrtf(ss * (1.f / 64.f) + EPS);
        u32x4 y;
#pragma unroll
        for (int e = 0; e < 4; ++e) { const float ga = bflo(gt[e]), gb = bfhi(gt[e]);
            const float ge0 = e < 2 ? g0[2 * e] : g1[2 * e - 4], ge1 = e < 2 ? g0[2 * e + 1] : g1[2 * e - 3];
            y[e] = pk2(o[2 * e] * rms * ge0 * siluf(ga), o[2 * e + 1] * rms * ge1 * siluf(gb)); }
        *(u32x4*)(Y + (size_t)r * D + ycol) = y;
    }
}

__device__ __forceinline__ void phase_final(const Params& p, const int wvs) {
    const int tid = wvs * 64 + lane_id_fresh(); const int lane = tid & 63, w = tid >> 6;
    const int gw = blockIdx.x * NWAVES + w, NGW = gridDim.x * NWAVES;
    for (int r = gw; r < BATCH * SEQ; r += NGW) {
        f32x4* xr = (f32x4*)(p.out + ((size_t)r << 10)) + lane;
        f32x4 v[4]; float ss = 0.f;
#pragma unroll
        for (int j = 0; j < 4; ++j) { v[j] = xr[64 * j]; ss += (v[j][0] * v[j][0] + v[j][1] * v[j][1]) + (v[j][2] * v[j][2] + v[j][3] * v[j][3]); }
        const float rstd = rsqrtf(wave_sum(ss) * (1.f / D) + EPS);
#pragma unroll
        for (int j = 0; j < 4; ++j) { const f32x4 g = *(const f32x4*)(p.norm_f + 4 * (lane + 64 * j)); xr[64 * j] = v[j] * rstd * g; }
    }
}

#define XB_TMO      128
#define XB_XCNT(j)  (256  + 64 * (j))
#define XB_XSUB(j)  (1280 + 64 * (j))
#define XB_XGEN(j)  (2304 + 64 * (j))
#define XB_TOP      3328
#define XB_TOPGEN   3392
#define XCD_BAR_WORDS 3456
#define XB_SPIN_CAP (1u << 18)

__device__ __forceinline__ unsigned xb_ld(unsigned* p)              { return __hip_atomic_load(p, __ATOMIC_RELAXED, __HIP_MEMORY_SCOPE_AGENT); }
__device__ __forceinline__ unsigned xb_add(unsigned* p, unsigned v) { return __hip_atomic_fetch_add(p, v, __ATOMIC_RELAXED, __HIP_MEMORY_SCOPE_AGENT); }
__device__ __forceinline__ unsigned xb_xcc_id() { return (unsigned)__builtin_amdgcn_s_getreg((3 << 11) | 20) & 0xFu; }
#define XB_SPIN(cond, bar) do { unsigned _sp = 0; while (cond) { __builtin_amdgcn_s_sleep(1); \
    if ((++_sp & 255u) == 0u) { if (xb_ld(&(bar)[XB_TMO])) break; if (_sp > XB_SPIN_CAP) { atomicAdd(&(bar)[XB_TMO], 1u); break; } } } } while (0)

struct XcdBarrier {
    unsigned* bar; unsigned x;
    volatile LAS unsigned* st;
};

__device__ __forceinline__ XcdBarrier xcd_barrier_post(unsigned* bar, volatile LAS unsigned* st) {
    XcdBarrier b; b.bar = bar; b.x = xb_xcc_id(); b.st = st;
    if (threadIdx.x == 0) (void)xb_add(&bar[XB_XCNT(b.x)], 1u);
    return b;
}
__device__ __forceinline__ void xcd_barrier_complete(unsigned* bar, unsigned x, unsigned& nloc, unsigned& nx) {
    const unsigned G = gridDim.x * gridDim.y * gridDim.z;
    unsigned sum, cnt, mine, sp = 0u;
    for (;;) {
        sum = 0u; cnt = 0u; mine = 0u;
#pragma unroll
        for (unsigned j = 0; j < 16; ++j) { const unsigned c = xb_ld(&bar[XB_XCNT(j)]); sum += c; cnt += (c > 0u) ? 1u : 0u; mine = (j == x) ? c : mine; }
        if (sum == G) break;
        __builtin_amdgcn_s_sleep(1);
        if ((++sp & 255u) == 0u) { if (xb_ld(&bar[XB_TMO])) break; if (sp > XB_SPIN_CAP) { atomicAdd(&bar[XB_TMO], 1u); break; } }
    }
    nloc = mine > 0u ? mine : 1u; nx = cnt > 0u ? cnt : 1u;
}

__device__ __forceinline__ void xcd_barrier(const XcdBarrier& b) {
    asm volatile("s_waitcnt vmcnt(0)" ::: "memory");
    __syncthreads();
    if (threadIdx.x == 0) {
        unsigned* bar = b.bar;
        __builtin_amdgcn_s_waitcnt(0);
        unsigned nloc = b.st[0], nx = b.st[1];
        if (nloc == 0u) { xcd_barrier_complete(bar, b.x, nloc, nx); b.st[0] = nloc; b.st[1] = nx; }
        const unsigned old = xb_add(&bar[XB_XSUB(b.x)], 1u);
        const unsigned gen = old / nloc;
        if (old + 1u == (gen + 1u) * nloc) {
            __builtin_amdgcn_fence(__ATOMIC_RELEASE, "agent");
            asm volatile("s_waitcnt vmcnt(0)" ::: "memory");
            const unsigned og = xb_add(&bar[XB_TOP], 1u);
            const unsigned tg = og / nx;
            if (og + 1u == (tg + 1u) * nx) xb_add(&bar[XB_TOPGEN], 1u);
            else XB_SPIN(xb_ld(&bar[XB_TOPGEN]) == tg, bar);
            __builtin_amdgcn_fence(__ATOMIC_ACQUIRE, "agent");
            xb_add(&bar[XB_XGEN(b.x)], 1u);
            asm volatile("s_waitcnt vmcnt(0)" ::: "memory");
        } else {
            XB_SPIN(xb_ld(&bar[XB_XGEN(b.x)]) == gen, bar);
            __builtin_amdgcn_fence(__ATOMIC_ACQUIRE, "agent");
            asm volatile("s_waitcnt vmcnt(0)" ::: "memory");
        }
    }
    __syncthreads();
}

__device__ __forceinline__ void gsync(cg::grid_group& grid) {
    asm volatile("s_waitcnt vmcnt(0) lgkmcnt(0)" ::: "memory");
    grid.sync();
    __builtin_amdgcn_fence(__ATOMIC_ACQUIRE, "agent");
    asm volatile("s_waitcnt vmcnt(0)" ::: "memory");
}
__global__ void __launch_bounds__(NTHR, 2) fwd_megakernel(Params p) {
    extern __shared__ __attribute__((aligned(16))) unsigned char lds_raw[];
    LAS unsigned char* lds = (LAS unsigned char*)lds_raw;
    cg::grid_group grid = cg::this_grid();
    const int G = gridDim.x, c = blockIdx.x;
    const int wvs = __builtin_amdgcn_readfirstlane((int)(threadIdx.x >> 6));
    { volatile LAS unsigned* st0 = (volatile LAS unsigned*)(lds + 143360 + 64); if (threadIdx.x < 2) st0[threadIdx.x] = 0u; }
    __syncthreads();
    const XcdBarrier xbar = xcd_barrier_post((unsigned*)(p.ws + WS_CTL) + 4096, (volatile LAS unsigned*)(lds + 143360 + 64));
    phase_prologue(p, lds, wvs);
    gsync(grid);
    const float* mods = (const float*)(p.ws + WS_MODS);
    float* Xc = (float*)(p.ws + WS_XC);
    bf16_t* HY = (bf16_t*)(p.ws + WS_HY); bf16_t* PB = (bf16_t*)(p.ws + WS_P);
    for (int l = 0; l < DEPTH; ++l) {
        const int lastl = (l == DEPTH - 1) ? 1 : 0;
        phase_norm<true>(p, l, lds, wvs);
        xcd_barrier(xbar);
        { pg8::Gemm g{HY, (const bf16_t*)(p.ws + WS_WIN), M, NP, D}; pg8::StaticOrder S; S.init(M, NP, G, c); pg8::EpiBf16<0> E{PB, NP};
          pg8::gemm_phase<pg8::EpiBf16<0>, pg8::StaticOrder, true, true>(lds, g, S, E, wvs); }
        xcd_barrier(xbar);
        phase_mixers(p, l, lds, wvs);
        xcd_barrier(xbar);
        phase_finalize(p, l, wvs);
        xcd_barrier(xbar);
        { pg8::Gemm g{HY, (const bf16_t*)(p.ws + WS_WOUT), M, D, D}; pg8::Order2 S; S.init(D, G, c, lastl); pg8::EpiRes E{p.out, Xc, mods + ((size_t)l * 17 * 6 + 2) * 1024};
          pg8::gemm_phase<pg8::EpiRes, pg8::Order2, true, true>(lds, g, S, E, wvs); }
        xcd_barrier(xbar);
        phase_norm<false>(p, l, lds, wvs);
        xcd_barrier(xbar);
        { pg8::Gemm g{HY, (const bf16_t*)(p.ws + WS_W1), M, DFF, D}; pg8::Order2 S; S.init(DFF, G, c, lastl); pg8::EpiBf16<1> E{PB, DFF};
          pg8::gemm_phase<pg8::EpiBf16<1>, pg8::Order2, true, true>(lds, g, S, E, wvs); }
        xcd_barrier(xbar);
        { pg8::Gemm g{PB, (const bf16_t*)(p.ws + WS_W2), M, D, DFF}; pg8::Order2 S; S.init(D, G, c, lastl); pg8::EpiRes E{p.out, Xc, mods + ((size_t)l * 17 * 6 + 5) * 1024};
          pg8::gemm_phase<pg8::EpiRes, pg8::Order2, true, true>(lds, g, S, E, wvs); }
        xcd_barrier(xbar);
    }
    phase_final(p, wvs);
}

extern "C" void kernel_launch(void* const* d_in, const int* in_sizes, int n_in, void* d_out, int out_size, void* d_ws, size_t ws_size, hipStream_t stream) {
    static int grid = 0;
    if (grid == 0) {
        if (n_in != 20 || ws_size < WS_END) { fprintf(stderr, "kernel_launch: need 20 inputs and >= %zu bytes of workspace (got %d, %zu)\n", (size_t)WS_END, n_in, ws_size); grid = -1; return; }
        int dev = 0, cus = 0, per_cu = 0;
        hipGetDevice(&dev); hipDeviceGetAttribute(&cus, hipDeviceAttributeMultiprocessorCount, dev);
        if (hipFuncSetAttribute((const void*)fwd_megakernel, hipFuncAttributeMaxDynamicSharedMemorySize, LDS_BYTES) != hipSuccess) { fprintf(stderr, "kernel_launch: hipFuncSetAttribute failed\n"); grid = -1; return; }
        if (hipOccupancyMaxActiveBlocksPerMultiprocessor(&per_cu, (const void*)fwd_megakernel, NTHR, LDS_BYTES) != hipSuccess || per_cu < 1) { fprintf(stderr, "kernel_launch: occupancy query says %d blocks/CU\n", per_cu); per_cu = 1; }
        (void)hipGetLastError();
        grid = cus;
    }
    if (grid < 0) return;
    hipMemsetAsync((char*)d_ws + WS_CTL, 0, 65536, stream);
    Params p{};
    const float** pp = (const float**)&p;
    for (int i = 0; i < 20; ++i) pp[i] = (const float*)d_in[i];
    p.out = (float*)d_out; p.ws = (unsigned char*)d_ws;
    void* args[] = {&p};
    hipError_t e = hipLaunchCooperativeKernel((const void*)fwd_megakernel, dim3(grid), dim3(NTHR), args, LDS_BYTES, stream);
    if (e != hipSuccess) fprintf(stderr, "cooperative launch failed: %s (grid %d)\n", hipGetErrorString(e), grid);
}
```

Measured before the change: 6.582 ms.

## Add DeltaNet prep phase, MFMA gate projection, drop initial copies, pair SWA q-tiles

Moves the DeltaNet short convolution, SiLU, L2 norm and key RoPE into a new grid-wide prep phase that writes packed bf16 q/k/v to a new workspace region. The sequential DeltaNet scan then only loads the prepared tiles instead of redoing the convolution inside its serial chunk loop. The change also replaces the scalar dot-product gate projection in the norm phase with a 16x16x32 MFMA over bf16 weights held in LDS, and removes the prologue copy of x and ctx by reading the inputs directly in layer 0. Other edits process two query tiles per pass in sliding-window attention and raise an unroll factor. The new phase costs an extra global barrier and extra memory traffic, and the gate weights now use bf16 precision.

```diff
diff --git a/kernel.hip b/kernel.hip
--- a/kernel.hip
+++ b/kernel.hip
@@ -63,12 +63,14 @@
 struct EpiRes {
     static constexpr bool PERM = false, AFTER_DRAIN = false;
     float* Xl; float* Xc; const float* gates;
+    const float* Xl_in; const float* Xc_in;
     __device__ __forceinline__ void operator()(const f32x4 (&acc)[2][2][4][2], const Unit& u, int wr, int wc, int fr, int fq) const {
         const int b = u.pm / 9, tt = u.pm - b * 9;
-        float* base = (tt == 0) ? Xc + ((size_t)(b * 256) << 10) : Xl + ((size_t)(b * 2048 + (tt - 1) * 256) << 10);
+        const size_t toff = (tt == 0) ? ((size_t)(b * 256) << 10) : ((size_t)(b * 2048 + (tt - 1) * 256) << 10);
+        float* base = ((tt == 0) ? Xc : Xl) + toff; const float* base_in = ((tt == 0) ? Xc_in : Xl_in) + toff;
         const float* g = gates + (size_t)((tt == 0) ? 16 : b) * 6144;
         const int col0 = u.pn * BM + wc * 32 + 4 * fq;
-        float* rp0 = base + ((size_t)(wr * 64 + fr) << 10) + col0;
+        float* rp0 = base + ((size_t)(wr * 64 + fr) << 10) + col0; const float* rq0 = base_in + ((size_t)(wr * 64 + fr) << 10) + col0;
 #pragma unroll
         for (int bj = 0; bj < 2; ++bj)
 #pragma unroll
@@ -76,7 +78,7 @@
 #pragma unroll
                 for (int ai = 0; ai < 2; ++ai) {
 #pragma unroll
-                    for (int m = 0; m < 4; ++m) { f32x4* pp = (f32x4*)(rp0 + (size_t)(ai * HALF + m * 16) * 1024 + bj * HALF + n * 16); f32x4 xv = *pp; xv = xv + gvv * acc[ai][bj][m][n]; *pp = xv; }
+                    for (int m = 0; m < 4; ++m) { const size_t eo = (size_t)(ai * HALF + m * 16) * 1024 + bj * HALF + n * 16; f32x4 xv = *(const f32x4*)(rq0 + eo); xv = xv + gvv * acc[ai][bj][m][n]; *(f32x4*)(rp0 + eo) = xv; }
                     asm volatile("" ::: "memory"); } }
     }
 };
@@ -209,7 +211,7 @@
 constexpr size_t MiB = 1u << 20;
 constexpr size_t WS_CTL = 0, WS_MODS = 1 * MiB, WS_ROPE = 3 * MiB, WS_LB = 3 * MiB + 512 * 1024, WS_AB = 4 * MiB;
 constexpr size_t WS_WIN = 7 * MiB, WS_WOUT = 13 * MiB, WS_W1 = 15 * MiB, WS_W2 = 23 * MiB, WS_XC = 32 * MiB, WS_HY = 48 * MiB, WS_P = 120 * MiB;
-constexpr size_t WS_OD = WS_P + 216 * MiB, WS_END = WS_P + 288 * MiB;
+constexpr size_t WS_OD = WS_P + 216 * MiB, WS_QKV = WS_P + 288 * MiB, WS_END = WS_QKV + 54 * MiB;
 constexpr int LDS_BYTES = 147456;
 constexpr int NWAVES = 8, NTHR = 512;
 
@@ -268,7 +270,7 @@
 #pragma unroll
         for (int i = 0; i < 17; ++i) acc[i] = 0.f;
         const float* wp = p.w_ada + ((size_t)l * 1024 + w * 128) * 6144 + col;
-#pragma unroll 8
+#pragma unroll 16
         for (int kk = 0; kk < 128; ++kk) {
             const float wv = wp[(size_t)kk * 6144];
             const LAS f32x4* s4 = (const LAS f32x4*)(sc + (w * 128 + kk) * 20);
@@ -300,8 +302,6 @@
           float cum = 0.f;
 #pragma unroll
           for (int l = 0; l < DEPTH; ++l) { if (l > 0) cum += v[l] / s; LB[(d * DEPTH + l) * 256 + cc] = cum; } } }
-    { const f32x4* src = (const f32x4*)p.x; f32x4* dst = (f32x4*)p.out; for (int i = gt; i < BATCH * SEQ * D / 4; i += GT) dst[i] = src[i];
-      const f32x4* s2 = (const f32x4*)p.ctx; f32x4* d2 = (f32x4*)(p.ws + WS_XC); for (int i = gt; i < BATCH * CTX * D / 4; i += GT) d2[i] = s2[i]; }
 }
 
 __device__ __forceinline__ void transpose_item(const float* W, int K, int ldw, int scol0, bf16_t* WT, int n0, int k0, LAS float* scr, int lane) {
@@ -320,7 +320,8 @@
     const int tid = wvs * 64 + lane_id_fresh(); const int lane = tid & 63, w = tid >> 6;
     const int gw = blockIdx.x * NWAVES + w, NGW = gridDim.x * NWAVES;
     const float* mods = (const float*)(p.ws + WS_MODS);
-    LAS float* wab = (LAS float*)lds;
+    constexpr int WST = 1032;
+    LAS bf16_t* wab = (LAS bf16_t*)lds;
     if (FIRST) {
         LAS float* scr = (LAS float*)(lds + 65536 + w * 8704);
         constexpr int I_IN = 16 * 96, I_OUT = 16 * 32, I_1 = 16 * 128, I_2 = 64 * 32;
@@ -337,24 +338,23 @@
         const float* wi = p.w_in + (size_t)l * D * DIN + 1024;
         for (int idx = tid; idx < 4096; idx += NTHR) { const int k = idx >> 2, j4 = (idx & 3) * 4; const f32x4 v = *(const f32x4*)(wi + (size_t)k * DIN + j4);
 #pragma unroll
-            for (int e = 0; e < 4; ++e) wab[(j4 + e) * 1024 + k] = v[e]; }
+            for (int e = 0; e < 4; ++e) wab[(j4 + e) * WST + k] = bf1(v[e]); }
         __syncthreads();
     }
     const float* nw = (FIRST ? p.norm1 : p.norm2) + l * D;
     bf16_t* H = (bf16_t*)(p.ws + WS_HY);
     float* AB = (float*)(p.ws + WS_AB);
     const float* Xc = (const float*)(p.ws + WS_XC);
+    int nrows = 0;
     for (int r = gw; r < M; r += NGW) {
+        ++nrows;
         if (!FIRST && l == DEPTH - 1 && (r % TPB) < CTX) continue;
-        const f32x4* xr = (const f32x4*)xrow_c(p.out, Xc, r) + lane;
+        const f32x4* xr = (const f32x4*)((FIRST && l == 0) ? xrow_c(p.x, p.ctx, r) : xrow_c(p.out, Xc, r)) + lane;
         f32x4 v[4]; float ss = 0.f;
 #pragma unroll
         for (int j = 0; j < 4; ++j) { v[j] = xr[64 * j]; ss += (v[j][0] * v[j][0] + v[j][1] * v[j][1]) + (v[j][2] * v[j][2] + v[j][3] * v[j][3]); }
         const float rstd = rsqrtf(wave_sum(ss) * (1.f / D) + EPS);
         const float* md = mods + ((size_t)l * 17 + cidx(r)) * 6144 + (FIRST ? 0 : 3 * 1024);
-        float acc[16];
-#pragma unroll
-        for (int o = 0; o < 16; ++o) acc[o] = 0.f;
         u32x2* hp = (u32x2*)(H + (size_t)r * D) + lane;
 #pragma unroll
         for (int j = 0; j < 4; ++j) { const int k = 4 * (lane + 64 * j);
@@ -363,15 +363,21 @@
 #pragma unroll
             for (int e = 0; e < 4; ++e) h[e] = (v[j][e] * rstd * g[e]) * (1.f + sl[e]) + sh[e];
             u32x2 o2; o2.x = pk2(h[0], h[1]); o2.y = pk2(h[2], h[3]); hp[64 * j] = o2;
-            if (FIRST) {
-#pragma unroll
-                for (int o = 0; o < 16; ++o) { const f32x4 wv = *(const LAS f32x4*)(wab + o * 1024 + k); acc[o] += (h[0] * wv[0] + h[1] * wv[1]) + (h[2] * wv[2] + h[3] * wv[3]); }
-            }
         }
-        if (FIRST) { float outv = 0.f;
-#pragma unroll
-            for (int o = 0; o < 16; ++o) { const float s = wave_sum(acc[o]); if (lane == o) outv = s; }
-            if (lane < 16) AB[(size_t)r * 16 + lane] = outv; }
+    }
+    if (FIRST) {
+        asm volatile("s_waitcnt vmcnt(0)" ::: "memory");
+        const int fr = lane & 15, fq = lane >> 4;
+        for (int b0 = 0; b0 < nrows; b0 += 16) {
+            const int kr = b0 + fr; const bool ok = kr < nrows; const bf16_t* hp = H + (size_t)(gw + (ok ? kr : 0) * NGW) * D + fq * 8;
+            f32x4 c = (f32x4){0.f, 0.f, 0.f, 0.f};
+#pragma unroll 8
+            for (int ks = 0; ks < 32; ++ks) { u32x4 av = *(const u32x4*)(hp + ks * 32); if (!ok) av = (u32x4){0u, 0u, 0u, 0u};
+                const bf16x8 bv = *(const LAS bf16x8*)(wab + fr * WST + ks * 32 + fq * 8);
+                c = __builtin_amdgcn_mfma_f32_16x16x32_bf16(__builtin_bit_cast(bf16x8, av), bv, c, 0, 0, 0); }
+#pragma unroll
+            for (int j = 0; j < 4; ++j) { const int k2 = b0 + fq * 4 + j; if (k2 < nrows) AB[(size_t)(gw + k2 * NGW) * 16 + fr] = c[j]; }
+        }
     }
 }
 
@@ -385,81 +391,108 @@
     u32x4 pb; pb[0] = bf1(a[0]) | ((unsigned)bf1(a[1]) << 16); pb[1] = bf1(a[2]) | ((unsigned)bf1(a[3]) << 16); pb[2] = bf1(b[0]) | ((unsigned)bf1(b[1]) << 16); pb[3] = bf1(b[2]) | ((unsigned)bf1(b[3]) << 16);
     return __builtin_bit_cast(bf16x8, pb);
 }
+__device__ __forceinline__ void phase_dnprep(const Params& p, int l, LAS unsigned char* lds, const int wvs) {
+    const int tid = wvs * 64 + lane_id_fresh();
+    constexpr int RST = 200;
+    LAS float* qs = (LAS float*)lds; LAS float* ks = qs + 64 * SST; LAS float* vs = ks + 64 * SST; LAS bf16_t* RAW = (LAS bf16_t*)(vs + 64 * SST);
+    const bf16_t* P = (const bf16_t*)(p.ws + WS_P);
+    bf16_t* QKV = (bf16_t*)(p.ws + WS_QKV);
+    const float* cw = p.dn_conv + (size_t)l * 5 * 768;
+    const int c4 = tid % 48, tg = tid / 48;
+    LAS float* cdst = ((c4 >> 4) == 0 ? qs : ((c4 >> 4) == 1 ? ks : vs)) + (c4 & 15) * 4;
+    for (int it = blockIdx.x; it < BATCH * 36 * 4; it += gridDim.x) {
+        const int h = it & 3, bc = it >> 2, b = bc / 36, nc = bc - b * 36;
+        const int base = b * TPB + nc * 64, lo = b * TPB + (nc < 4 ? 0 : CTX), hi = b * TPB + (nc < 4 ? CTX : TPB);
+        float wc[5][4];
+        { const int ch = c4 * 4, pcol = (ch >> 6) * 256 + h * 64 + (ch & 63);
+#pragma unroll
+          for (int t = 0; t < 5; ++t) { const f32x4 w4 = *(const f32x4*)(cw + t * 768 + pcol); wc[t][0] = w4[0]; wc[t][1] = w4[1]; wc[t][2] = w4[2]; wc[t][3] = w4[3]; } }
+#pragma unroll
+        for (int k = 0; k < 4; ++k) { const int q = tid + NTHR * k; if (q < 68 * 24) { const int rr = q / 24, pc = q - rr * 24; const int r = base - 2 + rr;
+            const u32x4 v = (r >= lo && r < hi) ? *(const u32x4*)(P + (size_t)r * NP + (pc >> 3) * 256 + h * 64 + (pc & 7) * 8) : (u32x4){0u, 0u, 0u, 0u};
+            *(LAS u32x4*)(RAW + rr * RST + pc * 8) = v; } }
+        __syncthreads();
+        if (tid < 480) {
+#pragma unroll
+            for (int m = 0; m < 7; ++m) { const int pp = tg + 10 * m; if (pp < 64) { float a0 = 0.f, a1 = 0.f, a2 = 0.f, a3 = 0.f;
+#pragma unroll
+                for (int t = 0; t < 5; ++t) { const u32x2 raw = *(const LAS u32x2*)(RAW + (pp + t) * RST + c4 * 4);
+                    a0 += bflo(raw[0]) * wc[t][0]; a1 += bfhi(raw[0]) * wc[t][1]; a2 += bflo(raw[1]) * wc[t][2]; a3 += bfhi(raw[1]) * wc[t][3]; }
+                f32x4 o; o[0] = a0 / (1.f + __expf(-a0)); o[1] = a1 / (1.f + __expf(-a1)); o[2] = a2 / (1.f + __expf(-a2)); o[3] = a3 / (1.f + __expf(-a3));
+                *(LAS f32x4*)(cdst + pp * SST) = o; } } }
+        __syncthreads();
+        { const int t = tid >> 3, part = tid & 7;
+          const f32x4 q0 = *(const LAS f32x4*)(qs + t * SST + part * 8), q1 = *(const LAS f32x4*)(qs + t * SST + part * 8 + 4);
+          const f32x4 k0 = *(const LAS f32x4*)(ks + t * SST + part * 8), k1 = *(const LAS f32x4*)(ks + t * SST + part * 8 + 4);
+          const f32x4 v0 = *(const LAS f32x4*)(vs + t * SST + part * 8), v1 = *(const LAS f32x4*)(vs + t * SST + part * 8 + 4);
+          float sq = (q0[0] * q0[0] + q0[1] * q0[1]) + (q0[2] * q0[2] + q0[3] * q0[3]) + (q1[0] * q1[0] + q1[1] * q1[1]) + (q1[2] * q1[2] + q1[3] * q1[3]);
+          float sk = (k0[0] * k0[0] + k0[1] * k0[1]) + (k0[2] * k0[2] + k0[3] * k0[3]) + (k1[0] * k1[0] + k1[1] * k1[1]) + (k1[2] * k1[2] + k1[3] * k1[3]);
+          sq = sum8(sq); sk = sum8(sk);
+          const float rq = rsqrtf(sq + EPS) * 0.125f, rk = rsqrtf(sk + EPS);
+          u32x4 qo, ko, vo;
+          qo[0] = pk2(q0[0] * rq, q0[1] * rq); qo[1] = pk2(q0[2] * rq, q0[3] * rq); qo[2] = pk2(q1[0] * rq, q1[1] * rq); qo[3] = pk2(q1[2] * rq, q1[3] * rq);
+          ko[0] = pk2(k0[0] * rk, k0[1] * rk); ko[1] = pk2(k0[2] * rk, k0[3] * rk); ko[2] = pk2(k1[0] * rk, k1[1] * rk); ko[3] = pk2(k1[2] * rk, k1[3] * rk);
+          vo[0] = pk2(v0[0], v0[1]); vo[1] = pk2(v0[2], v0[3]); vo[2] = pk2(v1[0], v1[1]); vo[3] = pk2(v1[2], v1[3]);
+          bf16_t* dst = QKV + ((size_t)(base + t) * 4 + h) * 192 + part * 8;
+          *(u32x4*)dst = qo; *(u32x4*)(dst + 64) = ko; *(u32x4*)(dst + 128) = vo; }
+        __syncthreads();
+    }
+    { bf16_t* Pw = (bf16_t*)(p.ws + WS_P); const float* rc = (const float*)(p.ws + WS_ROPE); const float* rs = rc + 2048 * 32;
+      const int gt = blockIdx.x * NTHR + tid, GT = gridDim.x * NTHR;
+      for (int idx = gt; idx < BATCH * SEQ * 8; idx += GT) { const int rl = idx >> 3, rem = idx & 7, kh = rem >> 2, g = rem & 3;
+          const int bb = rl >> 11, t = rl & 2047;
+          bf16_t* pp = Pw + (size_t)(bb * TPB + CTX + t) * NP + PC_SK + kh * 64 + g * 8;
+          const u32x4 r1 = *(const u32x4*)pp, r2 = *(const u32x4*)(pp + 32);
+          const f32x4 c0 = *(const f32x4*)(rc + t * 32 + g * 8), c1 = *(const f32x4*)(rc + t * 32 + g * 8 + 4), s0 = *(const f32x4*)(rs + t * 32 + g * 8), s1 = *(const f32x4*)(rs + t * 32 + g * 8 + 4);
+          u32x4 o1, o2;
+#pragma unroll
+          for (int e = 0; e < 4; ++e) { const float xa = bflo(r1[e]), xb = bfhi(r1[e]), ya = bflo(r2[e]), yb = bfhi(r2[e]);
+              const float ca = e < 2 ? c0[2 * e] : c1[2 * e - 4], cb = e < 2 ? c0[2 * e + 1] : c1[2 * e - 3], sa = e < 2 ? s0[2 * e] : s1[2 * e - 4], sb = e < 2 ? s0[2 * e + 1] : s1[2 * e - 3];
+              o1[e] = pk2(xa * ca - ya * sa, xb * cb - yb * sb); o2[e] = pk2(xa * sa + ya * ca, xb * sb + yb * cb); }
+          *(u32x4*)pp = o1; *(u32x4*)(pp + 32) = o2; } }
+}
+
 __device__ __forceinline__ void dn_seq(const Params& p, int l, int s, LAS unsigned char* lds, const int wvs) {
     const int tid = wvs * 64 + lane_id_fresh(); const int lane = tid & 63;
     const int b = s >> 3, h = (s >> 1) & 3, d = s & 1;
-    LAS float* qs = (LAS float*)lds; LAS float* ks = qs + 64 * SST; LAS float* vs = ks + 64 * SST;
-    LAS bf16_t* QH = (LAS bf16_t*)(vs + 64 * SST); LAS bf16_t* KH = QH + 64 * HST; LAS bf16_t* KTT = KH + 64 * HST; LAS bf16_t* LM = KTT + 64 * HST; LAS bf16_t* SCM = LM + 64 * HST; LAS bf16_t* OB = SCM + 64 * HST;
+    LAS bf16_t* QH = (LAS bf16_t*)lds; LAS bf16_t* KH = QH + 64 * HST; LAS bf16_t* VB = KH + 64 * HST; LAS bf16_t* KTT = VB + 64 * HST; LAS bf16_t* LM = KTT + 64 * HST; LAS bf16_t* SCM = LM + 64 * HST; LAS bf16_t* OB = SCM + 64 * HST;
     LAS float* LF = (LAS float*)(OB + 64 * HST);
     LAS bf16_t* DI = (LAS bf16_t*)(LF + 4 * 16 * 17);
     LAS float* GC = (LAS float*)(DI + 4 * 16 * 24); LAS float* EG = GC + 64; LAS float* BETA = EG + 64; LAS float* GL = BETA + 64;
-    const bf16_t* P = (const bf16_t*)(p.ws + WS_P);
+    const bf16_t* QKV = (const bf16_t*)(p.ws + WS_QKV);
     const float* AB = (const float*)(p.ws + WS_AB);
     bf16_t* OD = (bf16_t*)(p.ws + WS_OD) + (size_t)d * M * 512 + h * 64;
-    const float* cw = p.dn_conv + (size_t)l * 5 * 768;
     const float nA = -expf(p.dn_A_log[(l * 2 + d) * 4 + h]); const float dtb = p.dn_dt_bias[(l * 2 + d) * 4 + h];
     const int fr = lane & 15, fq = lane >> 4;
     const int V = wvs & 3, half = wvs >> 2;
     const f32x4 zero4 = (f32x4){0.f, 0.f, 0.f, 0.f};
-    constexpr int RST = 200;
-    LAS bf16_t* RAW = KTT;
-    const int c4 = tid % 48, tg = tid / 48;
-    float wc[5][4];
-    { const int ch = c4 * 4, pcol = (ch >> 6) * 256 + h * 64 + (ch & 63);
-#pragma unroll
-      for (int t = 0; t < 5; ++t) { const f32x4 w4 = *(const f32x4*)(cw + t * 768 + pcol); wc[t][0] = w4[0]; wc[t][1] = w4[1]; wc[t][2] = w4[2]; wc[t][3] = w4[3]; } }
-    LAS float* cdst = ((c4 >> 4) == 0 ? qs : ((c4 >> 4) == 1 ? ks : vs)) + (c4 & 15) * 4;
-    u32x4 praw[4]; float pa = 0.f, pb_ = 0.f;
-    { const int nc0 = d == 0 ? 0 : 3; const int base0 = b * TPB + nc0 * 64, lo0 = b * TPB, hi0 = b * TPB + CTX;
-#pragma unroll
-      for (int k = 0; k < 4; ++k) { const int q = tid + NTHR * k; const int rr = q / 24, pc = q - rr * 24; const int r = base0 - 2 + rr;
-          praw[k] = (q < 68 * 24 && r >= lo0 && r < hi0) ? *(const u32x4*)(P + (size_t)r * NP + (pc >> 3) * 256 + h * 64 + (pc & 7) * 8) : (u32x4){0u, 0u, 0u, 0u}; }
+    u32x4 praw[3]; float pa = 0.f, pb_ = 0.f;
+    { const int nc0 = d == 0 ? 0 : 3; const int base0 = b * TPB + nc0 * 64;
+#pragma unroll
+      for (int k = 0; k < 3; ++k) { const int q = tid + NTHR * k; const int rr = q / 24, pc = q - rr * 24; praw[k] = *(const u32x4*)(QKV + ((size_t)(base0 + rr) * 4 + h) * 192 + pc * 8); }
       if (wvs == 0) { const int r = base0 + (d ? 63 - lane : lane); pa = AB[(size_t)r * 16 + d * 4 + h]; pb_ = AB[(size_t)r * 16 + 8 + d * 4 + h]; } }
     f32x4 Sacc[4];
 #pragma unroll
     for (int T = 0; T < 4; ++T) Sacc[T] = zero4;
     for (int ci = 0; ci < 36; ++ci) {
         const int nc = d == 0 ? ci : (ci < 4 ? 3 - ci : 39 - ci);
-        const int base = b * TPB + nc * 64, seg_lo = b * TPB + (nc < 4 ? 0 : CTX), seg_hi = b * TPB + (nc < 4 ? CTX : TPB);
-#pragma unroll
-        for (int k = 0; k < 4; ++k) { const int q = tid + NTHR * k; if (q < 68 * 24) { const int rr = q / 24, pc = q - rr * 24; *(LAS u32x4*)(RAW + rr * RST + pc * 8) = praw[k]; } }
+        const int base = b * TPB + nc * 64;
+#pragma unroll
+        for (int k = 0; k < 3; ++k) { const int q = tid + NTHR * k; const int rr = q / 24, pc = q - rr * 24; const int t = d ? 63 - rr : rr;
+            LAS bf16_t* dst = (pc < 8 ? QH : (pc < 16 ? KH : VB)) + t * HST + (pc & 7) * 8; *(LAS u32x4*)dst = praw[k]; }
         const float a_in = pa, b_in = pb_;
-        if (ci + 1 < 36) { const int c2 = ci + 1; const int nc2 = d == 0 ? c2 : (c2 < 4 ? 3 - c2 : 39 - c2);
-            const int base2 = b * TPB + nc2 * 64, lo2 = b * TPB + (nc2 < 4 ? 0 : CTX), hi2 = b * TPB + (nc2 < 4 ? CTX : TPB);
-#pragma unroll
-            for (int k = 0; k < 4; ++k) { const int q = tid + NTHR * k; const int rr = q / 24, pc = q - rr * 24; const int r = base2 - 2 + rr;
-                praw[k] = (q < 68 * 24 && r >= lo2 && r < hi2) ? *(const u32x4*)(P + (size_t)r * NP + (pc >> 3) * 256 + h * 64 + (pc & 7) * 8) : (u32x4){0u, 0u, 0u, 0u}; }
+        if (ci + 1 < 36) { const int c2 = ci + 1; const int nc2 = d == 0 ? c2 : (c2 < 4 ? 3 - c2 : 39 - c2); const int base2 = b * TPB + nc2 * 64;
+#pragma unroll
+            for (int k = 0; k < 3; ++k) { const int q = tid + NTHR * k; const int rr = q / 24, pc = q - rr * 24; praw[k] = *(const u32x4*)(QKV + ((size_t)(base2 + rr) * 4 + h) * 192 + pc * 8); }
             if (wvs == 0) { const int r = base2 + (d ? 63 - lane : lane); pa = AB[(size_t)r * 16 + d * 4 + h]; pb_ = AB[(size_t)r * 16 + 8 + d * 4 + h]; } }
-        __syncthreads();
-        if (tid < 480) {
-#pragma unroll
-            for (int m = 0; m < 7; ++m) { const int pp = tg + 10 * m; if (pp < 64) { float a0 = 0.f, a1 = 0.f, a2 = 0.f, a3 = 0.f;
-#pragma unroll
-                for (int t = 0; t < 5; ++t) { const u32x2 raw = *(const LAS u32x2*)(RAW + (pp + t) * RST + c4 * 4);
-                    a0 += bflo(raw[0]) * wc[t][0]; a1 += bfhi(raw[0]) * wc[t][1]; a2 += bflo(raw[1]) * wc[t][2]; a3 += bfhi(raw[1]) * wc[t][3]; }
-                f32x4 o; o[0] = a0 / (1.f + __expf(-a0)); o[1] = a1 / (1.f + __expf(-a1)); o[2] = a2 / (1.f + __expf(-a2)); o[3] = a3 / (1.f + __expf(-a3));
-                const int pq = d ? 63 - pp : pp; *(LAS f32x4*)(cdst + pq * SST) = o; } } }
-        if (wvs == 0) { const float ai = a_in, bi = b_in;
-            const float xs = ai + dtb; const float sp = xs > 20.f ? xs : log1pf(expf(xs)); float x = nA * sp;
+        if (wvs == 0) { const float xs = a_in + dtb; const float sp = xs > 15.f ? xs : (xs < -15.f ? __expf(xs) : __logf(1.f + __expf(xs))); float x = nA * sp;
 #pragma unroll
             for (int o = 1; o < 64; o <<= 1) { const float y = __shfl_up(x, o); if (lane >= o) x += y; }
-            GC[lane] = x; EG[lane] = __expf(x); BETA[lane] = 1.f / (1.f + expf(-bi)); if (lane == 63) { GL[0] = x; GL[1] = __expf(x); } }
-        __syncthreads();
-        { const int t = tid >> 3, part = tid & 7;
-          const f32x4 q0 = *(const LAS f32x4*)(qs + t * SST + part * 8), q1 = *(const LAS f32x4*)(qs + t * SST + part * 8 + 4);
-          const f32x4 k0 = *(const LAS f32x4*)(ks + t * SST + part * 8), k1 = *(const LAS f32x4*)(ks + t * SST + part * 8 + 4);
-          float sq = (q0[0] * q0[0] + q0[1] * q0[1]) + (q0[2] * q0[2] + q0[3] * q0[3]) + (q1[0] * q1[0] + q1[1] * q1[1]) + (q1[2] * q1[2] + q1[3] * q1[3]);
-          float sk = (k0[0] * k0[0] + k0[1] * k0[1]) + (k0[2] * k0[2] + k0[3] * k0[3]) + (k1[0] * k1[0] + k1[1] * k1[1]) + (k1[2] * k1[2] + k1[3] * k1[3]);
-          sq = sum8(sq); sk = sum8(sk);
-          const float rq = rsqrtf(sq + EPS) * 0.125f, rk = rsqrtf(sk + EPS), ekt = __expf(GL[0] - GC[t]);
-          u32x4 qo, ko;
-          qo[0] = pk2(q0[0] * rq, q0[1] * rq); qo[1] = pk2(q0[2] * rq, q0[3] * rq); qo[2] = pk2(q1[0] * rq, q1[1] * rq); qo[3] = pk2(q1[2] * rq, q1[3] * rq);
-          ko[0] = pk2(k0[0] * rk, k0[1] * rk); ko[1] = pk2(k0[2] * rk, k0[3] * rk); ko[2] = pk2(k1[0] * rk, k1[1] * rk); ko[3] = pk2(k1[2] * rk, k1[3] * rk);
-          *(LAS u32x4*)(QH + t * HST + part * 8) = qo; *(LAS u32x4*)(KH + t * HST + part * 8) = ko;
-          const float rke = rk * ekt;
-#pragma unroll
-          for (int e = 0; e < 4; ++e) { KTT[(part * 8 + e) * HST + t] = bf1(k0[e] * rke); KTT[(part * 8 + 4 + e) * HST + t] = bf1(k1[e] * rke); } }
-        __syncthreads();
+            GC[lane] = x; EG[lane] = __expf(x); BETA[lane] = 1.f / (1.f + __expf(-b_in)); if (lane == 63) { GL[0] = x; GL[1] = __expf(x); } }
+        __syncthreads();
+        { const int t = tid >> 3, part = tid & 7; const u32x4 kr = *(const LAS u32x4*)(KH + t * HST + part * 8); const float ekt = __expf(GL[0] - GC[t]);
+#pragma unroll
+          for (int e = 0; e < 4; ++e) { KTT[(part * 8 + 2 * e) * HST + t] = bf1(bflo(kr[e]) * ekt); KTT[(part * 8 + 2 * e + 1) * HST + t] = bf1(bfhi(kr[e]) * ekt); } }
         { const int I = wvs >> 1;
 #pragma unroll
           for (int jj = 0; jj < 2; ++jj) { const int J = 2 * (wvs & 1) + jj; f32x4 ckk = zero4, cqk = zero4;
@@ -488,7 +521,7 @@
 #pragma unroll
               for (int s2 = 0; s2 < 2; ++s2) c = __builtin_amdgcn_mfma_f32_16x16x32_bf16(ldA_perm(KH, I * 16 + fr, s2, fq), Bs[s2], c, 0, 0, 0);
 #pragma unroll
-              for (int r = 0; r < 4; ++r) { const int i = I * 16 + fq * 4 + r; R[I][r] = BETA[i] * (vs[i * SST + V * 16 + fr] - EG[i] * c[r]); } }
+              for (int r = 0; r < 4; ++r) { const int i = I * 16 + fq * 4 + r; R[I][r] = BETA[i] * (bflo((unsigned)VB[i * HST + V * 16 + fr]) - EG[i] * c[r]); } }
 #pragma unroll
           for (int ii = 0; ii < 2; ++ii) { const int I = 2 * half + ii; f32x4 c = zero4;
 #pragma unroll
@@ -621,16 +654,19 @@
 
 constexpr int KST = 72, VST = 136;
 __device__ __forceinline__ void swa_unit(const Params& p, int l, int unit, LAS unsigned char* lds, const int wvs) {
-    const int tid = wvs * 64 + lane_id_fresh(); const int lane = tid & 63, w = tid >> 6;
+    const int tid = wvs * 64 + lane_id_fresh(); const int lane = tid & 63;
     const int b = unit / 36, rem = unit - b * 36, kvh = rem / 18, qb = rem - kvh * 18;
     const bool qctx = qb < 2;
     const bf16_t* P = (const bf16_t*)(p.ws + WS_P);
     const float* rc = (const float*)(p.ws + WS_ROPE); const float* rs = rc + 2048 * 32;
     bf16_t* Y = (bf16_t*)(p.ws + WS_HY);
     LAS bf16_t* Ks = (LAS bf16_t*)lds; LAS bf16_t* Vt = Ks + 128 * KST;
-    const int hh = w >> 1, qhalf = w & 1, head = kvh * 4 + hh;
+    const int hh = wvs >> 1, qhalf = wvs & 1, head = kvh * 4 + hh;
     const int fr = lane & 15, fq = lane >> 4;
     const int rowq0 = b * TPB + qb * 128 + qhalf * 64;
+    const int f0 = (!qctx && qb == 2) ? 1 : 0, nl = qctx ? 0 : 3 - f0 - (qb == 17 ? 1 : 0), nkb = nl + 2;
+#define SWA_BLK(j) ((j) < nl ? qb - 1 + f0 + (j) : (j) - nl)
+#define SWA_REL(j) ((j) < nl ? f0 + (j) - 1 : 0)
     bf16x8 qf[4][2];
 #pragma unroll
     for (int qt = 0; qt < 4; ++qt) {
@@ -647,79 +683,73 @@
         for (int e = 0; e < 4; ++e) { o1[e] = pk2(a1[2 * e] * 0.125f, a1[2 * e + 1] * 0.125f); o2[e] = pk2(a2[2 * e] * 0.125f, a2[2 * e + 1] * 0.125f); }
         qf[qt][0] = __builtin_bit_cast(bf16x8, o1); qf[qt][1] = __builtin_bit_cast(bf16x8, o2);
     }
+    const int skey = tid >> 2, sg = tid & 3;
     const float sink = p.swa_sink[l * 8 + head];
     float mrun[4], lrun[4]; f32x4 O[4][4];
 #pragma unroll
     for (int qt = 0; qt < 4; ++qt) { mrun[qt] = sink; lrun[qt] = 1.f;
 #pragma unroll
         for (int dv = 0; dv < 4; ++dv) O[qt][dv] = (f32x4){0.f, 0.f, 0.f, 0.f}; }
-    for (int ki = 0; ki < 5; ++ki) {
-        int blk, rel; bool valid, local;
-        if (qctx) { blk = ki; valid = ki < 2; local = false; rel = 0; }
-        else if (ki < 3) { blk = qb - 1 + ki; valid = blk >= 2 && blk <= 17; local = true; rel = ki - 1; }
-        else { blk = ki - 3; valid = true; local = false; rel = 0; }
-        if (!valid) continue;
-        const int rowk0 = b * TPB + blk * 128;
-        {
-            const int key = tid >> 2, g = tid & 3; const bf16_t* kp = P + (size_t)(rowk0 + key) * NP + PC_SK + kvh * 64 + g * 8;
-            const u32x4 r1 = *(const u32x4*)kp, r2 = *(const u32x4*)(kp + 32);
-            u32x4 o1 = r1, o2 = r2;
-            if (local) { float a1[8], a2[8];
-#pragma unroll
-                for (int e = 0; e < 4; ++e) { a1[2 * e] = bflo(r1[e]); a1[2 * e + 1] = bfhi(r1[e]); a2[2 * e] = bflo(r2[e]); a2[2 * e + 1] = bfhi(r2[e]); }
-                const int t = (blk - 2) * 128 + key; const float* cp = rc + t * 32 + g * 8; const float* sp = rs + t * 32 + g * 8;
-#pragma unroll
-                for (int e = 0; e < 8; ++e) { const float cs = cp[e], sn = sp[e]; const float x1 = a1[e] * cs - a2[e] * sn, x2 = a1[e] * sn + a2[e] * cs; a1[e] = x1; a2[e] = x2; }
-#pragma unroll
-                for (int e = 0; e < 4; ++e) { o1[e] = pk2(a1[2 * e], a1[2 * e + 1]); o2[e] = pk2(a2[2 * e], a2[2 * e + 1]); } }
-            *(LAS u32x4*)(Ks + key * KST + g * 8) = o1; *(LAS u32x4*)(Ks + key * KST + 32 + g * 8) = o2;
-#pragma unroll
-            for (int it = 0; it < 2; ++it) { const int idx = tid + NTHR * it; const int vk = idx >> 3, vg = idx & 7;
-                const u32x4 rv = *(const u32x4*)(P + (size_t)(rowk0 + vk) * NP + PC_SV + kvh * 64 + vg * 8);
-#pragma unroll
-                for (int e = 0; e < 4; ++e) { Vt[(vg * 8 + 2 * e) * VST + vk] = (bf16_t)(rv[e] & 0xffffu); Vt[(vg * 8 + 2 * e + 1) * VST + vk] = (bf16_t)(rv[e] >> 16); } }
-        }
-        __syncthreads();
-#pragma unroll
-        for (int qt = 0; qt < 4; ++qt) {
-            f32x4 Sx[8];
-#pragma unroll
-            for (int kt = 0; kt < 8; ++kt) { Sx[kt] = (f32x4){0.f, 0.f, 0.f, 0.f};
+    for (int j = 0; j < nkb; ++j) {
+        const int rel = SWA_REL(j);
+        u32x4 kreg[2], vreg[2];
+        { const int rowk0 = b * TPB + SWA_BLK(j) * 128; const bf16_t* kp = P + (size_t)(rowk0 + skey) * NP + PC_SK + kvh * 64 + sg * 8;
+          kreg[0] = *(const u32x4*)kp; kreg[1] = *(const u32x4*)(kp + 32);
+#pragma unroll
+          for (int it = 0; it < 2; ++it) { const int idx = tid + NTHR * it; vreg[it] = *(const u32x4*)(P + (size_t)(rowk0 + (idx >> 3)) * NP + PC_SV + kvh * 64 + (idx & 7) * 8); } }
+        *(LAS u32x4*)(Ks + skey * KST + sg * 8) = kreg[0]; *(LAS u32x4*)(Ks + skey * KST + 32 + sg * 8) = kreg[1];
+#pragma unroll
+        for (int it = 0; it < 2; ++it) { const int idx = tid + NTHR * it; const int vk = idx >> 3, vg = idx & 7;
+#pragma unroll
+            for (int e = 0; e < 4; ++e) { Vt[(vg * 8 + 2 * e) * VST + vk] = (bf16_t)(vreg[it][e] & 0xffffu); Vt[(vg * 8 + 2 * e + 1) * VST + vk] = (bf16_t)(vreg[it][e] >> 16); } }
+        __syncthreads();
+#pragma unroll
+        for (int qp2 = 0; qp2 < 2; ++qp2) {
+            f32x4 Sx[2][8];
+#pragma unroll
+            for (int kt = 0; kt < 8; ++kt) { Sx[0][kt] = (f32x4){0.f, 0.f, 0.f, 0.f}; Sx[1][kt] = (f32x4){0.f, 0.f, 0.f, 0.f};
 #pragma unroll
                 for (int kk = 0; kk < 2; ++kk) { const bf16x8 A = *(const LAS bf16x8*)(Ks + (kt * 16 + fr) * KST + kk * 32 + fq * 8);
-                    Sx[kt] = __builtin_amdgcn_mfma_f32_16x16x32_bf16(A, qf[qt][kk], Sx[kt], 0, 0, 0); } }
-            if (rel != 0) { int qi = qhalf * 64 + qt * 16 + fr; asm volatile("" : "+v"(qi));
+                    Sx[0][kt] = __builtin_amdgcn_mfma_f32_16x16x32_bf16(A, qf[2 * qp2][kk], Sx[0][kt], 0, 0, 0);
+                    Sx[1][kt] = __builtin_amdgcn_mfma_f32_16x16x32_bf16(A, qf[2 * qp2 + 1][kk], Sx[1][kt], 0, 0, 0); } }
+#pragma unroll
+            for (int u = 0; u < 2; ++u) { const int qt = 2 * qp2 + u;
+                if (rel != 0) { int qi = qhalf * 64 + qt * 16 + fr; asm volatile("" : "+v"(qi));
+#pragma unroll
+                    for (int kt = 0; kt < 8; ++kt)
+#pragma unroll
+                        for (int jx = 0; jx < 4; ++jx) { const int kx = kt * 16 + fq * 4 + jx; const bool ok = rel < 0 ? (kx >= qi) : (kx <= qi); if (!ok) Sx[u][kt][jx] = -1e30f; } }
+                float mx = -1e30f;
+#pragma unroll
+                for (int kt = 0; kt < 8; ++kt) mx = fmaxf(mx, fmaxf(fmaxf(Sx[u][kt][0], Sx[u][kt][1]), fmaxf(Sx[u][kt][2], Sx[u][kt][3])));
+                mx = xrow16_max(mx);
+                const float mnew = fmaxf(mrun[qt], mx); const float alpha = __expf(mrun[qt] - mnew); mrun[qt] = mnew;
+                float rsum = 0.f;
 #pragma unroll
                 for (int kt = 0; kt < 8; ++kt)
 #pragma unroll
-                    for (int j = 0; j < 4; ++j) { const int kx = kt * 16 + fq * 4 + j; const bool ok = rel < 0 ? (kx >= qi) : (kx <= qi); if (!ok) Sx[kt][j] = -1e30f; } }
-            float mx = -1e30f;
-#pragma unroll
-            for (int kt = 0; kt < 8; ++kt) mx = fmaxf(mx, fmaxf(fmaxf(Sx[kt][0], Sx[kt][1]), fmaxf(Sx[kt][2], Sx[kt][3])));
-            mx = xrow16_max(mx);
-            const float mnew = fmaxf(mrun[qt], mx); const float alpha = __expf(mrun[qt] - mnew); mrun[qt] = mnew;
-            float rsum = 0.f;
-#pragma unroll
-            for (int kt = 0; kt < 8; ++kt)
-#pragma unroll
-                for (int j = 0; j < 4; ++j) { const float e = __expf(Sx[kt][j] - mnew); Sx[kt][j] = e; rsum += e; }
-            rsum = xrow16_sum(rsum);
-            lrun[qt] = lrun[qt] * alpha + rsum;
-#pragma unroll
-            for (int dv = 0; dv < 4; ++dv) O[qt][dv] = O[qt][dv] * alpha;
+                    for (int jx = 0; jx < 4; ++jx) { const float e = __expf(Sx[u][kt][jx] - mnew); Sx[u][kt][jx] = e; rsum += e; }
+                rsum = xrow16_sum(rsum);
+                lrun[qt] = lrun[qt] * alpha + rsum;
+#pragma unroll
+                for (int dv = 0; dv < 4; ++dv) O[qt][dv] = O[qt][dv] * alpha; }
 #pragma unroll
             for (int ks2 = 0; ks2 < 4; ++ks2) {
-                u32x4 pb; pb[0] = pk2(Sx[2 * ks2][0], Sx[2 * ks2][1]); pb[1] = pk2(Sx[2 * ks2][2], Sx[2 * ks2][3]); pb[2] = pk2(Sx[2 * ks2 + 1][0], Sx[2 * ks2 + 1][1]); pb[3] = pk2(Sx[2 * ks2 + 1][2], Sx[2 * ks2 + 1][3]);
-                const bf16x8 Bp = __builtin_bit_cast(bf16x8, pb);
+                bf16x8 Bp[2];
+#pragma unroll
+                for (int u = 0; u < 2; ++u) { u32x4 pb; pb[0] = pk2(Sx[u][2 * ks2][0], Sx[u][2 * ks2][1]); pb[1] = pk2(Sx[u][2 * ks2][2], Sx[u][2 * ks2][3]); pb[2] = pk2(Sx[u][2 * ks2 + 1][0], Sx[u][2 * ks2 + 1][1]); pb[3] = pk2(Sx[u][2 * ks2 + 1][2], Sx[u][2 * ks2 + 1][3]); Bp[u] = __builtin_bit_cast(bf16x8, pb); }
 #pragma unroll
                 for (int dv = 0; dv < 4; ++dv) { const LAS bf16_t* vp = Vt + (dv * 16 + fr) * VST + ks2 * 32 + fq * 4;
                     const u32x2 lo = *(const LAS u32x2*)vp, hi = *(const LAS u32x2*)(vp + 16);
-                    u32x4 av; av[0] = lo[0]; av[1] = lo[1]; av[2] = hi[0]; av[3] = hi[1];
-                    O[qt][dv] = __builtin_amdgcn_mfma_f32_16x16x32_bf16(__builtin_bit_cast(bf16x8, av), Bp, O[qt][dv], 0, 0, 0); }
+                    u32x4 av; av[0] = lo[0]; av[1] = lo[1]; av[2] = hi[0]; av[3] = hi[1]; const bf16x8 Av = __builtin_bit_cast(bf16x8, av);
+                    O[2 * qp2][dv] = __builtin_amdgcn_mfma_f32_16x16x32_bf16(Av, Bp[0], O[2 * qp2][dv], 0, 0, 0);
+                    O[2 * qp2 + 1][dv] = __builtin_amdgcn_mfma_f32_16x16x32_bf16(Av, Bp[1], O[2 * qp2 + 1][dv], 0, 0, 0); }
             }
         }
         __syncthreads();
     }
+#undef SWA_BLK
+#undef SWA_REL
 #pragma unroll
     for (int qt = 0; qt < 4; ++qt) { const float inv = 1.f / lrun[qt]; const int row = rowq0 + qt * 16 + fr;
 #pragma unroll
@@ -821,10 +851,10 @@
     nloc = mine > 0u ? mine : 1u; nx = cnt > 0u ? cnt : 1u;
 }
 
-__device__ __forceinline__ void xcd_barrier(const XcdBarrier& b) {
+__device__ __forceinline__ void xcd_barrier(const XcdBarrier& b, const int wvs) {
     asm volatile("s_waitcnt vmcnt(0)" ::: "memory");
     __syncthreads();
-    if (threadIdx.x == 0) {
+    if (wvs == 0 && lane_id_fresh() == 0) {
         unsigned* bar = b.bar;
         __builtin_amdgcn_s_waitcnt(0);
         unsigned nloc = b.st[0], nx = b.st[1];
@@ -873,25 +903,27 @@
     for (int l = 0; l < DEPTH; ++l) {
         const int lastl = (l == DEPTH - 1) ? 1 : 0;
         phase_norm<true>(p, l, lds, wvs);
-        xcd_barrier(xbar);
+        xcd_barrier(xbar, wvs);
         { pg8::Gemm g{HY, (const bf16_t*)(p.ws + WS_WIN), M, NP, D}; pg8::StaticOrder S; S.init(M, NP, G, c); pg8::EpiBf16<0> E{PB, NP};
           pg8::gemm_phase<pg8::EpiBf16<0>, pg8::StaticOrder, true, true>(lds, g, S, E, wvs); }
-        xcd_barrier(xbar);
+        xcd_barrier(xbar, wvs);
+        phase_dnprep(p, l, lds, wvs);
+        xcd_barrier(xbar, wvs);
         phase_mixers(p, l, lds, wvs);
-        xcd_barrier(xbar);
+        xcd_barrier(xbar, wvs);
         phase_finalize(p, l, wvs);
-        xcd_barrier(xbar);
-        { pg8::Gemm g{HY, (const bf16_t*)(p.ws + WS_WOUT), M, D, D}; pg8::Order2 S; S.init(D, G, c, lastl); pg8::EpiRes E{p.out, Xc, mods + ((size_t)l * 17 * 6 + 2) * 1024};
+        xcd_barrier(xbar, wvs);
+        { pg8::Gemm g{HY, (const bf16_t*)(p.ws + WS_WOUT), M, D, D}; pg8::Order2 S; S.init(D, G, c, lastl); pg8::EpiRes E{p.out, Xc, mods + ((size_t)l * 17 * 6 + 2) * 1024, l == 0 ? p.x : (const float*)p.out, l == 0 ? p.ctx : (const float*)Xc};
           pg8::gemm_phase<pg8::EpiRes, pg8::Order2, true, true>(lds, g, S, E, wvs); }
-        xcd_barrier(xbar);
+        xcd_barrier(xbar, wvs);
         phase_norm<false>(p, l, lds, wvs);
-        xcd_barrier(xbar);
+        xcd_barrier(xbar, wvs);
         { pg8::Gemm g{HY, (const bf16_t*)(p.ws + WS_W1), M, DFF, D}; pg8::Order2 S; S.init(DFF, G, c, lastl); pg8::EpiBf16<1> E{PB, DFF};
           pg8::gemm_phase<pg8::EpiBf16<1>, pg8::Order2, true, true>(lds, g, S, E, wvs); }
-        xcd_barrier(xbar);
-        { pg8::Gemm g{PB, (const bf16_t*)(p.ws + WS_W2), M, D, DFF}; pg8::Order2 S; S.init(D, G, c, lastl); pg8::EpiRes E{p.out, Xc, mods + ((size_t)l * 17 * 6 + 5) * 1024};
+        xcd_barrier(xbar, wvs);
+        { pg8::Gemm g{PB, (const bf16_t*)(p.ws + WS_W2), M, D, DFF}; pg8::Order2 S; S.init(D, G, c, lastl); pg8::EpiRes E{p.out, Xc, mods + ((size_t)l * 17 * 6 + 5) * 1024, (const float*)p.out, (const float*)Xc};
           pg8::gemm_phase<pg8::EpiRes, pg8::Order2, true, true>(lds, g, S, E, wvs); }
-        xcd_barrier(xbar);
+        xcd_barrier(xbar, wvs);
     }
     phase_final(p, wvs);
 }
```

Measured after the change: 6.470 ms. Within noise of the previous version (-1.7%).
